# Kernel optimization log

Hardware: AMD Instinct MI355X
Metric: run time of the kernel (lower is better)

## Reference

```python
"""One inference step of a hybrid decoder trunk (DEPTH layers) serving prompt and sample requests.

Each layer: pre-RMSNorm -> ONE combined input projection whose columns are split into
  attention head group: q, k, v (N_HEADS_A x HEAD_DIM each) + SiLU gate (W_A)
  RG-LRU channel group: recurrent input (W_R) + SiLU gate (W_R)
Attention branch: causal dilated sliding-window attention, every head runs the three
(window, dilation) patterns (128,1), (512,4), (2048,16) with T5 relative bias; the three
pattern outputs are merged per position/head weighted by their softmax denominators.
RG-LRU branch: causal depthwise conv (width 4) -> block-diagonal gates -> RG-LRU scan.
Each branch: RMSNorm, times SiLU(gate); concatenated -> ONE output projection -> residual.
Final RMSNorm after the last layer.

Inputs: x_prompt (BATCH, SEQ, D_MODEL); x_sample (DEC_BATCH, DEC_SEQ, D_MODEL);
  cache_win_k, cache_win_v (DEPTH, DEC_BATCH, WB, N_HEADS_A, HEAD_DIM), WB = min(WINDOW_MAX, PAST_LEN)
  state_conv (DEPTH, DEC_BATCH, CONV_W-1, W_R); state_lru (DEPTH, DEC_BATCH, W_R); weights.
Outputs tuple:
  y_prompt (BATCH, SEQ, D_MODEL), y_sample (DEC_BATCH, DEC_SEQ, D_MODEL),
  new_win_k_prompt, new_win_v_prompt (DEPTH, BATCH, min(WINDOW_MAX, SEQ), N_HEADS_A, HEAD_DIM),
  new_conv_prompt (DEPTH, BATCH, CONV_W-1, W_R), new_lru_prompt (DEPTH, BATCH, W_R),
  new_win_k_sample, new_win_v_sample (DEPTH, DEC_BATCH, WB, N_HEADS_A, HEAD_DIM),
  new_conv_sample (DEPTH, DEC_BATCH, CONV_W-1, W_R), new_lru_sample (DEPTH, DEC_BATCH, W_R).
"""
import math
import jax, jax.numpy as jnp
from jax import lax

D_MODEL = 1024
BATCH = 8
SEQ = 2048
DEPTH = 1
DEC_BATCH = 32
DEC_SEQ = 8
PAST_LEN = 16384

HEAD_DIM = 64
N_HEADS_A = 16
W_A = N_HEADS_A * HEAD_DIM
W_R = D_MODEL
N_LRU_BLOCKS = 16
LRU_BLOCK = W_R // N_LRU_BLOCKS
D_MIX = W_A + W_R
D_PROJ = 4 * W_A + 2 * W_R
CONV_W = 4
LRU_C = 8.0
DILATIONS = (1, 4, 16)
N_STEPS = 128
WINDOW_MAX = 2048
BLOCK = 128
N_BUCKETS = 32
MAX_EXACT = 16
MAX_DISTANCE = 2048
EPS = 1e-6
SCALE = HEAD_DIM ** -0.5
NEG_INF = -1e30


def rmsnorm(x, g):
    xf = x.astype(jnp.float32)
    y = xf * lax.rsqrt(jnp.mean(xf * xf, axis=-1, keepdims=True) + EPS)
    return (y * g.astype(jnp.float32)).astype(x.dtype)


def t5_bucket(dist):
    nf = jnp.maximum(dist, 1).astype(jnp.float32)
    large = MAX_EXACT + (jnp.log(nf / MAX_EXACT) / math.log(MAX_DISTANCE / MAX_EXACT)
                         * (N_BUCKETS - MAX_EXACT)).astype(jnp.int32)
    large = jnp.minimum(large, N_BUCKETS - 1)
    return jnp.where(dist < MAX_EXACT, dist, large)


def dilated_band_prompt(q, k, v, rel_bias, dil):
    """Full-sequence causal dilated window: gather positions by stride into dil
    subsequences, then banded blocks (previous + current block) per subsequence.
    q,k,v: (B, L, H, Dh) -> o (B, L, H, Dh), lse (B, L, H)."""
    B, L, H, Dh = q.shape
    span = dil * BLOCK
    Lp = -(-L // span) * span
    nb = Lp // span

    def to_sub(x):
        x = jnp.pad(x, ((0, 0), (0, Lp - L), (0, 0), (0, 0)))
        x = x.reshape(B, Lp // dil, dil, H, Dh).transpose(0, 2, 1, 3, 4)
        return x.reshape(B, dil, nb, BLOCK, H, Dh)

    qs, ks, vs = to_sub(q), to_sub(k), to_sub(v)

    def with_prev(x):
        prev = jnp.pad(x, ((0, 0), (0, 0), (1, 0), (0, 0), (0, 0), (0, 0)))[:, :, :nb]
        return jnp.concatenate([prev, x], axis=3)

    kb, vb = with_prev(ks), with_prev(vs)
    i = jnp.arange(BLOCK)[:, None]
    j = jnp.arange(2 * BLOCK)[None, :]
    diff = i - j + BLOCK
    band = (diff >= 0) & (diff <= N_STEPS)
    first = (jnp.arange(nb) > 0)[:, None, None] | (j >= BLOCK)[None]
    valid = band[None] & first
    bias = rel_bias[t5_bucket(jnp.maximum(diff, 0) * dil)].transpose(2, 0, 1)
    logits = jnp.einsum('brnqhd,brnkhd->brnhqk', qs, kb).astype(jnp.float32) * SCALE
    logits = logits + bias.astype(jnp.float32)
    logits = jnp.where(valid[None, None, :, None], logits, NEG_INF)
    lse = jax.nn.logsumexp(logits, axis=-1)
    p = jnp.exp(logits - lse[..., None]).astype(v.dtype)
    o = jnp.einsum('brnhqk,brnkhd->brnqhd', p, vb)
    o = o.reshape(B, dil, Lp // dil, H, Dh).transpose(0, 2, 1, 3, 4).reshape(B, Lp, H, Dh)[:, :L]
    lse = lse.transpose(0, 1, 2, 4, 3).reshape(B, dil, Lp // dil, H)
    lse = lse.transpose(0, 2, 1, 3).reshape(B, Lp, H)[:, :L]
    return o, lse


def dilated_gather_sample(q, k_ctx, v_ctx, rel_bias, dil, q_start):
    """Decode-step dilated window: gather keys at distances 0, dil, ..., N_STEPS*dil.
    q: (B, T, H, Dh); k_ctx, v_ctx: (B, C, H, Dh); query t sits at ctx index q_start + t."""
    T = q.shape[1]
    steps = jnp.arange(N_STEPS + 1)
    idx = q_start + jnp.arange(T)[:, None] - dil * steps[None, :]
    valid = idx >= 0
    idx_c = jnp.maximum(idx, 0)
    kg = k_ctx[:, idx_c]
    vg = v_ctx[:, idx_c]
    bias = rel_bias[t5_bucket(dil * steps)].T[:, None, :]
    logits = jnp.einsum('bthd,btshd->bhts', q, kg).astype(jnp.float32) * SCALE
    logits = logits + bias.astype(jnp.float32)
    logits = jnp.where(valid[None, None], logits, NEG_INF)
    lse = jax.nn.logsumexp(logits, axis=-1)
    p = jnp.exp(logits - lse[..., None]).astype(v_ctx.dtype)
    o = jnp.einsum('bhts,btshd->bthd', p, vg)
    return o, lse.transpose(0, 2, 1)


def mixer_layer(x, k_past, v_past, conv_past, h_past, rel_bias, norm_in, w_in, norm_attn,
                norm_lru, conv_w, conv_b, w_gate_x, b_gate_x, w_gate_a, b_gate_a, lru_param, w_out):
    B, T, _ = x.shape
    h = rmsnorm(x, norm_in)
    proj = h @ w_in
    q, k, v, g_a, x_r, g_r = jnp.split(
        proj, [W_A, 2 * W_A, 3 * W_A, 4 * W_A, 4 * W_A + W_R], axis=-1)
    q = q.reshape(B, T, N_HEADS_A, HEAD_DIM)
    k = k.reshape(B, T, N_HEADS_A, HEAD_DIM)
    v = v.reshape(B, T, N_HEADS_A, HEAD_DIM)

    if k_past is None:
        outs = [dilated_band_prompt(q, k, v, rel_bias, d) for d in DILATIONS]
        nkeep = min(WINDOW_MAX, T)
        new_k, new_v = k[:, -nkeep:], v[:, -nkeep:]
    else:
        wb = k_past.shape[1]
        k_ctx = jnp.concatenate([k_past, k], axis=1)
        v_ctx = jnp.concatenate([v_past, v], axis=1)
        outs = [dilated_gather_sample(q, k_ctx, v_ctx, rel_bias, d, wb) for d in DILATIONS]
        new_k, new_v = k_ctx[:, -wb:], v_ctx[:, -wb:]
    lses = jnp.stack([o_l[1] for o_l in outs], axis=0)
    wts = jax.nn.softmax(lses, axis=0)
    o_att = jnp.sum(wts[..., None] * jnp.stack([o_l[0] for o_l in outs], axis=0).astype(jnp.float32), axis=0)
    o_att = o_att.astype(x.dtype).reshape(B, T, W_A)
    y_att = rmsnorm(o_att, norm_attn) * jax.nn.silu(g_a)

    xpad = jnp.concatenate([conv_past.astype(x_r.dtype), x_r], axis=1)
    xc = conv_b + sum(conv_w[tap] * xpad[:, tap:tap + T] for tap in range(CONV_W))
    new_conv = xpad[:, -(CONV_W - 1):]
    xb = xc.reshape(B, T, N_LRU_BLOCKS, LRU_BLOCK)
    gate_x = jax.nn.sigmoid(jnp.einsum('bthi,hij->bthj', xb, w_gate_x).reshape(B, T, W_R) + b_gate_x)
    gate_a = jax.nn.sigmoid(jnp.einsum('bthi,hij->bthj', xb, w_gate_a).reshape(B, T, W_R) + b_gate_a)
    log_a = -LRU_C * gate_a.astype(jnp.float32) * jax.nn.softplus(-lru_param.astype(jnp.float32))
    a = jnp.exp(log_a)
    bx = jnp.sqrt(-jnp.expm1(2.0 * log_a)) * (gate_x * xc).astype(jnp.float32)

    def step(hc, ab):
        a_t, b_t = ab
        hc = a_t * hc + b_t
        return hc, hc

    h_last, hs = lax.scan(step, h_past.astype(jnp.float32),
                          (a.transpose(1, 0, 2), bx.transpose(1, 0, 2)))
    o_lru = hs.transpose(1, 0, 2).astype(x.dtype)
    y_lru = rmsnorm(o_lru, norm_lru) * jax.nn.silu(g_r)

    y = x + jnp.concatenate([y_att, y_lru], axis=-1) @ w_out
    return y, new_k, new_v, new_conv, h_last.astype(h_past.dtype)


def setup_inputs(seed: int = 0) -> dict:
    key = jax.random.key(seed)
    ks = jax.random.split(key, 20)
    wb = min(WINDOW_MAX, PAST_LEN)
    nrm = jax.random.normal
    a0 = jax.random.uniform(ks[16], (DEPTH, W_R), minval=0.9, maxval=0.999)
    s = a0 ** (1.0 / LRU_C)
    return {
        'x_prompt': nrm(ks[0], (BATCH, SEQ, D_MODEL), jnp.float32),
        'x_sample': nrm(ks[1], (DEC_BATCH, DEC_SEQ, D_MODEL), jnp.float32),
        'cache_win_k': nrm(ks[2], (DEPTH, DEC_BATCH, wb, N_HEADS_A, HEAD_DIM), jnp.float32),
        'cache_win_v': nrm(ks[3], (DEPTH, DEC_BATCH, wb, N_HEADS_A, HEAD_DIM), jnp.float32),
        'state_conv': nrm(ks[4], (DEPTH, DEC_BATCH, CONV_W - 1, W_R), jnp.float32),
        'state_lru': 0.5 * nrm(ks[5], (DEPTH, DEC_BATCH, W_R), jnp.float32),
        'rel_bias': 0.1 * nrm(ks[6], (N_BUCKETS, N_HEADS_A), jnp.float32),
        'norm_in': 1.0 + 0.01 * nrm(ks[7], (DEPTH, D_MODEL), jnp.float32),
        'w_in': nrm(ks[8], (DEPTH, D_MODEL, D_PROJ), jnp.float32) * D_MODEL ** -0.5,
        'norm_attn': 1.0 + 0.01 * nrm(ks[9], (DEPTH, W_A), jnp.float32),
        'norm_lru': 1.0 + 0.01 * nrm(ks[10], (DEPTH, W_R), jnp.float32),
        'conv_w': nrm(ks[11], (DEPTH, CONV_W, W_R), jnp.float32) * CONV_W ** -0.5,
        'conv_b': 0.01 * nrm(ks[12], (DEPTH, W_R), jnp.float32),
        'w_gate_x': nrm(ks[13], (DEPTH, N_LRU_BLOCKS, LRU_BLOCK, LRU_BLOCK), jnp.float32) * LRU_BLOCK ** -0.5,
        'b_gate_x': 0.01 * nrm(ks[14], (DEPTH, W_R), jnp.float32),
        'w_gate_a': nrm(ks[15], (DEPTH, N_LRU_BLOCKS, LRU_BLOCK, LRU_BLOCK), jnp.float32) * LRU_BLOCK ** -0.5,
        'b_gate_a': 0.01 * nrm(ks[17], (DEPTH, W_R), jnp.float32),
        'lru_param': jnp.log(s) - jnp.log1p(-s),
        'w_out': nrm(ks[18], (DEPTH, D_MIX, D_MODEL), jnp.float32) * D_MIX ** -0.5,
        'norm_final': 1.0 + 0.01 * nrm(ks[19], (D_MODEL,), jnp.float32),
    }


def reference(x_prompt, x_sample, cache_win_k, cache_win_v, state_conv, state_lru, rel_bias,
              norm_in, w_in, norm_attn, norm_lru, conv_w, conv_b, w_gate_x, b_gate_x,
              w_gate_a, b_gate_a, lru_param, w_out, norm_final):
    xp, xs = x_prompt, x_sample
    kp_l, vp_l, cp_l, hp_l = [], [], [], []
    ks_l, vs_l, cs_l, hs_l = [], [], [], []
    for l in range(DEPTH):
        layer_w = (rel_bias, norm_in[l], w_in[l], norm_attn[l], norm_lru[l], conv_w[l], conv_b[l],
                   w_gate_x[l], b_gate_x[l], w_gate_a[l], b_gate_a[l], lru_param[l], w_out[l])
        conv0 = jnp.zeros((xp.shape[0], CONV_W - 1, W_R), xp.dtype)
        h0 = jnp.zeros((xp.shape[0], W_R), state_lru.dtype)
        xp, kp, vp, cp, hp = mixer_layer(xp, None, None, conv0, h0, *layer_w)
        xs, ks_, vs_, cs_, hs_ = mixer_layer(xs, cache_win_k[l], cache_win_v[l], state_conv[l],
                                             state_lru[l], *layer_w)
        kp_l.append(kp); vp_l.append(vp); cp_l.append(cp); hp_l.append(hp)
        ks_l.append(ks_); vs_l.append(vs_); cs_l.append(cs_); hs_l.append(hs_)
    y_prompt = rmsnorm(xp, norm_final)
    y_sample = rmsnorm(xs, norm_final)
    return (y_prompt, y_sample,
            jnp.stack(kp_l), jnp.stack(vp_l), jnp.stack(cp_l), jnp.stack(hp_l),
            jnp.stack(ks_l), jnp.stack(vs_l), jnp.stack(cs_l), jnp.stack(hs_l))
```

## Files before the change

kernel.hip:

```cpp
#include <hip/hip_runtime.h>
#include <hip/hip_bf16.h>
#include <cstdio>
#include <cstdint>
#include <cmath>

#ifndef MK_N_LAUNCHES
#define MK_N_LAUNCHES 1
#endif

constexpr int DM = 1024, NBATCH = 8, SEQ = 2048, DECB = 32, DECT = 8, WBK = 2048, NHEAD = 16, HDIM = 64;
constexpr int MP = NBATCH * SEQ;
constexpr int MS = DECB * DECT;
constexpr int MT = MP + MS;
constexpr int NPROJ = 6144, DMIX = 2048;
constexpr float EPS = 1e-6f;
constexpr float LOG2E = 1.4426950408889634f;
constexpr float QSCALE = 0.125f * LOG2E;
constexpr size_t O_YP = 0, O_YS = 16777216, O_KP = 17039360, O_VP = 33816576, O_CP = 50593792, O_LP = 50618368,
                 O_KS = 50626560, O_VS = 117735424, O_CS = 184844288, O_LS = 184942592;
constexpr size_t MiB = 1u << 20;
constexpr size_t WS_CTL = 0, CTL_ZERO_BYTES = 1 * MiB;
constexpr size_t WS_WIN = 2 * MiB;
constexpr size_t WS_WOUT = 14 * MiB;
constexpr size_t WS_WG = 18 * MiB;
constexpr size_t WS_TAB = 19 * MiB;
constexpr size_t WS_XN = 32 * MiB;
constexpr size_t WS_P = 66 * MiB;
constexpr size_t WS_Y = 261 * MiB;
constexpr size_t WS_SSQ = 326 * MiB;
constexpr size_t WS_SPO = 330 * MiB;
constexpr size_t WS_SPM = 339 * MiB;
constexpr size_t WS_END = 341 * MiB;
constexpr size_t PREG = (size_t)MT * 1024;
constexpr int TAB_BT = 0, TAB_LA0 = 16 * 3 * 132;

namespace pg8 {
#define PG8_LAS __attribute__((address_space(3)))
typedef unsigned short bf16_t;
typedef short bf16x8 __attribute__((ext_vector_type(8)));
typedef float f32x4 __attribute__((ext_vector_type(4)));
typedef unsigned u32x4 __attribute__((ext_vector_type(4)));
constexpr int BM = 256, BK = 64, HALF = 128, HTB = HALF * BK * 2  , STAGE_BYTES = 8 * HTB, NXCD = 8, WGM = 8;

__host__ __device__ __forceinline__ int lds_byte(int r, int c) { const int st = (r >> 4) * 2 + (c >> 5), rr = r & 15, cc = c & 31, ob = rr * 64 + cc * 2; return st * 1024 + (ob ^ (((ob >> 9) & 1) << 5)); }
__host__ __device__ __forceinline__ void stage_rc(int b, int& R, int& C) { const int st = b / 1024, sb = b % 1024, swz = sb ^ (((sb >> 9) & 1) << 5); R = (st >> 1) * 16 + swz / 64; C = (st & 1) * 32 + (swz % 64) / 2; }
__host__ __device__ __forceinline__ int perm32(int rho) { const int n = rho >> 4, i = rho & 15; return 8 * (i >> 2) + 4 * n + (i & 3); }

struct Unit { int pm, pn; };
struct Gemm { const bf16_t* A; const bf16_t* Bt; int M, N, K; };

struct StaticOrder {
    int nM, nN, nwg, G, c;
    __host__ __device__ void init(int M, int N, int G_, int c_) { nM = M / BM; nN = N / BM; nwg = nM * nN; G = G_; c = c_; }
    __host__ __device__ bool next(int i, Unit& u) const {
        const long L = (long)i * G + c; if (L >= nwg) return false;
        int wgid = (int)L; { const int q = nwg / NXCD, r = nwg % NXCD, xcd = wgid % NXCD, off = wgid / NXCD; wgid = (xcd < r ? xcd * (q + 1) : r * (q + 1) + (xcd - r) * q) + off; }
        const int nig = WGM * nN, gid = wgid / nig, fm = gid * WGM, gsz = (nM - fm) < WGM ? (nM - fm) : WGM;
        u.pm = fm + ((wgid % nig) % gsz); u.pn = (wgid % nig) / gsz; return true;
    }
    __device__ __forceinline__ void a_ready(const Unit&) const {}
    __device__ __forceinline__ void done(const Unit&) const {}
};

__device__ __forceinline__ unsigned cvt_pk_bf16(float lo, float hi) { unsigned r; asm volatile("v_cvt_pk_bf16_f32 %0, %1, %2" : "=v"(r) : "v"(lo), "v"(hi)); return r; }

struct EpiProj {
    static constexpr bool PERM = true, AFTER_DRAIN = false, MID = false;
    bf16_t* P; float* out;
    __device__ __forceinline__ void mid(f32x4 (&)[2][2][4][2], int, int, int) const {}
    __device__ __forceinline__ void operator()(const f32x4 (&acc)[2][2][4][2], const Unit& u, int ui, int wr, int wc, int fr, int fq) const {
        const int t = u.pn >> 2;
        const int colr = (u.pn & 3) * BM + wc * 32 + 8 * fq;
        const float sc = (t == 0) ? QSCALE : 1.f;
        bf16_t* base = P + (size_t)t * PREG;
        const bool smp = (u.pm == (MP / BM));
        float* fo = nullptr;
        if (t == 1) fo = out + (smp ? O_KS : O_KP); else if (t == 2) fo = out + (smp ? O_VS : O_VP);
        const int row0 = u.pm * BM + wr * 64 + fr;
#pragma unroll
        for (int ai = 0; ai < 2; ++ai)
#pragma unroll
            for (int m = 0; m < 4; ++m) {
                const int row = row0 + ai * HALF + m * 16;
                bf16_t* rowp = base + (size_t)row * 1024 + colr;
                size_t frow = (size_t)row;
                if (smp) { const int sr = row - MP; frow = (size_t)(sr >> 3) * 2048 + 2040 + (sr & 7); }
#pragma unroll
                for (int bj = 0; bj < 2; ++bj) {
                    const f32x4 a0 = acc[ai][bj][m][0], a1 = acc[ai][bj][m][1];
                    u32x4 w; w.x = cvt_pk_bf16(a0[0] * sc, a0[1] * sc); w.y = cvt_pk_bf16(a0[2] * sc, a0[3] * sc); w.z = cvt_pk_bf16(a1[0] * sc, a1[1] * sc); w.w = cvt_pk_bf16(a1[2] * sc, a1[3] * sc);
                    *(u32x4*)(rowp + bj * HALF) = w;
                    if (fo) { float* fp = fo + frow * 1024 + colr + bj * HALF; *(f32x4*)fp = a0; *(f32x4*)(fp + 4) = a1; }
                }
            }
    }
};

struct EpiOut {
    static constexpr bool PERM = false, AFTER_DRAIN = false, MID = true;
    const float* xp; const float* xs; float* out; const PG8_LAS float* rs;
    __device__ __forceinline__ void mid(f32x4 (&acc)[2][2][4][2], int ui, int wr, int fr) const {
        const PG8_LAS float* t = rs + (ui & 1) * 512;
#pragma unroll
        for (int ai = 0; ai < 2; ++ai)
#pragma unroll
            for (int m = 0; m < 4; ++m) { const float f = t[(ai * HALF + wr * 64 + m * 16 + fr) * 2];
#pragma unroll
                for (int bj = 0; bj < 2; ++bj)
#pragma unroll
                    for (int n = 0; n < 2; ++n) acc[ai][bj][m][n] = acc[ai][bj][m][n] * f; }
    }
    __device__ __forceinline__ void operator()(const f32x4 (&acc)[2][2][4][2], const Unit& u, int ui, int wr, int wc, int fr, int fq) const {
        const PG8_LAS float* t = rs + (ui & 1) * 512;
        const bool smp = (u.pm == (MP / BM));
        const int col0 = u.pn * BM + wc * 32 + 4 * fq;
#pragma unroll
        for (int ai = 0; ai < 2; ++ai)
#pragma unroll
            for (int m = 0; m < 4; ++m) {
                const int rl = ai * HALF + wr * 64 + m * 16 + fr, row = u.pm * BM + rl;
                const float f = t[rl * 2 + 1];
                const float* xr = smp ? xs + (size_t)(row - MP) * 1024 : xp + (size_t)row * 1024;
                float* orow = out + (size_t)row * 1024;
#pragma unroll
                for (int bj = 0; bj < 2; ++bj)
#pragma unroll
                    for (int n = 0; n < 2; ++n) { const int c = col0 + bj * HALF + n * 16; const f32x4 xv = *(const f32x4*)(xr + c); *(f32x4*)(orow + c) = xv + acc[ai][bj][m][n] * f; }
            }
    }
};

template <class Epi, class Sched, bool ALIGN_EPI = false, bool SP2 = false>
__device__ __forceinline__ void gemm_phase(PG8_LAS unsigned char* lds, const Gemm g, const Sched& S, const Epi& E) {
    const int tid = threadIdx.x, wid = __builtin_amdgcn_readfirstlane(tid >> 6), lane = tid & 63, wr = wid >> 2, wc = wid & 3, fr = lane & 15, fq = lane >> 4;
    const int K = g.K, nt = K / BK;
    unsigned voffA[2], voffB[2];
#pragma unroll
    for (int i = 0; i < 2; ++i) { int R, C; stage_rc(tid * 16 + i * 8192, R, C); const int Rb = Epi::PERM ? ((R & ~31) + perm32(R & 31)) : R;
        voffA[i] = (unsigned)(R * K + C) * 2u; voffB[i] = (unsigned)(Rb * K + C) * 2u; }
    const size_t kstep = (size_t)(BK * 2);
    const size_t hstep = (size_t)HALF * K * 2;
    const size_t tstep = 2 * hstep;
    const unsigned ldsw = (unsigned)wid * 1024u;
    const int aoff = lds_byte(wr * 64 + fr, fq * 8), boff = lds_byte(wc * 32 + fr, fq * 8);
#define PG8_SA(b, h) (((b) * 2 + (h)) * HTB)
#define PG8_SB(b, h) ((4 + (b) * 2 + (h)) * HTB)
#define PG8_STAGE(bufoff, gbase, voff) do { _Pragma("unroll") for (int _i = 0; _i < 2; ++_i) \
        __builtin_amdgcn_global_load_lds((const unsigned*)((const char*)(gbase) + (voff)[_i]), (PG8_LAS unsigned*)(lds + (bufoff) + ldsw + _i * 8192), 16, 0, 0); } while (0)
#define PG8_LDA(dst, b, h) do { _Pragma("unroll") for (int m = 0; m < 4; ++m) _Pragma("unroll") for (int k = 0; k < 2; ++k) dst[m][k] = *(const PG8_LAS bf16x8*)(lds + PG8_SA(b, h) + aoff + m * 2048 + k * 1024); } while (0)
#define PG8_LDB(dst, b, h) do { _Pragma("unroll") for (int n = 0; n < 2; ++n) _Pragma("unroll") for (int k = 0; k < 2; ++k) dst[n][k] = *(const PG8_LAS bf16x8*)(lds + PG8_SB(b, h) + boff + n * 2048 + k * 1024); } while (0)
#define PG8_MMA(ai, bj, At, Bt) do { __builtin_amdgcn_s_setprio(1); _Pragma("unroll") for (int m = 0; m < 4; ++m) _Pragma("unroll") for (int n = 0; n < 2; ++n) _Pragma("unroll") for (int k = 0; k < 2; ++k) \
        acc[ai][bj][m][n] = __builtin_amdgcn_mfma_f32_16x16x32_bf16(Bt[n][k], At[m][k], acc[ai][bj][m][n], 0, 0, 0); __builtin_amdgcn_s_setprio(0); } while (0)
#define PG8_WAIT_V(n) asm volatile("s_waitcnt vmcnt(" #n ")" ::: "memory")
#define PG8_WAIT_L(n) asm volatile("s_waitcnt lgkmcnt(" #n ")" ::: "memory")
#define PG8_BAR __builtin_amdgcn_s_barrier()
#define PG8_SCHED __builtin_amdgcn_sched_barrier(0)
    Unit cur, nxt; int ui = 0;
    if (!S.next(0, cur)) return;
    f32x4 acc[2][2][4][2];
#pragma unroll
    for (int a = 0; a < 2; ++a)
#pragma unroll
        for (int b = 0; b < 2; ++b)
#pragma unroll
            for (int m = 0; m < 4; ++m)
#pragma unroll
                for (int n = 0; n < 2; ++n) acc[a][b][m][n] = (f32x4){0.f, 0.f, 0.f, 0.f};
    bf16x8 At[4][2], B0[2][2], B1[2][2];
    const char* cA = (const char*)g.A + (size_t)cur.pm * tstep; const char* cB = (const char*)g.Bt + (size_t)cur.pn * tstep;
    S.a_ready(cur);
    if constexpr (SP2) {
        PG8_STAGE(PG8_SB(0, 0), cB, voffB); PG8_STAGE(PG8_SB(0, 1), cB + hstep, voffB); PG8_STAGE(PG8_SA(0, 0), cA, voffA); PG8_STAGE(PG8_SA(0, 1), cA + hstep, voffA);
        if (wr == 1) PG8_BAR;
        PG8_WAIT_V(2); PG8_BAR;
        PG8_STAGE(PG8_SB(1, 0), cB + kstep, voffB); PG8_STAGE(PG8_SA(1, 0), cA + kstep, voffA); PG8_STAGE(PG8_SB(1, 1), cB + hstep + kstep, voffB);
        PG8_WAIT_V(6); PG8_BAR;
    } else {
        PG8_STAGE(PG8_SB(0, 0), cB, voffB); PG8_STAGE(PG8_SA(0, 0), cA, voffA); PG8_STAGE(PG8_SB(0, 1), cB + hstep, voffB); PG8_STAGE(PG8_SA(0, 1), cA + hstep, voffA);
        if (wr == 1) PG8_BAR;
        PG8_WAIT_V(4); PG8_BAR;
        PG8_STAGE(PG8_SB(1, 0), cB + kstep, voffB); PG8_STAGE(PG8_SA(1, 0), cA + kstep, voffA); PG8_STAGE(PG8_SB(1, 1), cB + hstep + kstep, voffB);
        PG8_WAIT_V(6); PG8_BAR;
    }
    for (;;) {
        const bool has_next = S.next(ui + 1, nxt);
        const char* nA = has_next ? (const char*)g.A + (size_t)nxt.pm * tstep : cA; const char* nB = has_next ? (const char*)g.Bt + (size_t)nxt.pn * tstep : cB;
        for (int t = 0; t < nt; t += 2) {
            if constexpr (Epi::MID) { if (t == (nt >> 1)) E.mid(acc, ui, wr, fr); }
            const bool last = (t == nt - 2);
            const char* a1 = cA + (size_t)(t + 1) * kstep;
            const char* a2 = last ? nA : cA + (size_t)(t + 2) * kstep; const char* b2 = last ? nB : cB + (size_t)(t + 2) * kstep;
            const char* a3 = a2 + kstep; const char* b3 = b2 + kstep;
            if (last && has_next) S.a_ready(nxt);
            if constexpr (SP2) {
            PG8_LDB(B0, 0, 0); PG8_LDB(B1, 0, 1); PG8_SCHED; PG8_LDA(At, 0, 0); PG8_STAGE(PG8_SA(1, 1), a1 + hstep, voffA);
            PG8_WAIT_V(8); PG8_WAIT_L(0); PG8_BAR; PG8_MMA(0, 0, At, B0); PG8_MMA(0, 1, At, B1); PG8_BAR; PG8_SCHED;
            PG8_LDA(At, 0, 1); PG8_STAGE(PG8_SB(0, 0), b2, voffB); PG8_STAGE(PG8_SB(0, 1), b2 + hstep, voffB); PG8_STAGE(PG8_SA(0, 0), a2, voffA);
            PG8_WAIT_V(8); PG8_WAIT_L(0); PG8_BAR; PG8_MMA(1, 0, At, B0); PG8_MMA(1, 1, At, B1); PG8_BAR; PG8_SCHED;
            PG8_LDB(B0, 1, 0); PG8_LDB(B1, 1, 1); PG8_SCHED; PG8_LDA(At, 1, 0); PG8_STAGE(PG8_SA(0, 1), a2 + hstep, voffA);
            PG8_WAIT_V(8); PG8_WAIT_L(0); PG8_BAR; PG8_MMA(0, 0, At, B0); PG8_MMA(0, 1, At, B1); PG8_BAR; PG8_SCHED;
            PG8_LDA(At, 1, 1); PG8_STAGE(PG8_SB(1, 0), b3, voffB); PG8_STAGE(PG8_SB(1, 1), b3 + hstep, voffB); PG8_STAGE(PG8_SA(1, 0), a3, voffA);
            PG8_WAIT_V(8); PG8_WAIT_L(0); PG8_BAR; PG8_MMA(1, 0, At, B0); PG8_MMA(1, 1, At, B1); PG8_BAR; PG8_SCHED;
            } else {
            PG8_LDB(B0, 0, 0); PG8_SCHED; PG8_LDA(At, 0, 0); PG8_STAGE(PG8_SA(1, 1), a1 + hstep, voffA);
            PG8_WAIT_L(8); PG8_BAR; PG8_WAIT_L(0); PG8_MMA(0, 0, At, B0); PG8_BAR; PG8_SCHED;
            PG8_LDB(B1, 0, 1); PG8_STAGE(PG8_SB(0, 0), b2, voffB);
            PG8_BAR; PG8_WAIT_L(0); PG8_MMA(0, 1, At, B1); PG8_BAR;
            PG8_LDA(At, 0, 1); PG8_STAGE(PG8_SA(0, 0), a2, voffA);
            PG8_BAR; PG8_WAIT_L(0); PG8_MMA(1, 0, At, B0); PG8_BAR; PG8_SCHED;
            PG8_STAGE(PG8_SB(0, 1), b2 + hstep, voffB);
            PG8_WAIT_V(6); PG8_BAR; PG8_MMA(1, 1, At, B1); PG8_BAR;
            PG8_LDB(B0, 1, 0); PG8_SCHED; PG8_LDA(At, 1, 0); PG8_STAGE(PG8_SA(0, 1), a2 + hstep, voffA);
            PG8_WAIT_L(8); PG8_BAR; PG8_WAIT_L(0); PG8_MMA(0, 0, At, B0); PG8_BAR; PG8_SCHED;
            PG8_LDB(B1, 1, 1); PG8_STAGE(PG8_SB(1, 0), b3, voffB);
            PG8_BAR; PG8_WAIT_L(0); PG8_MMA(0, 1, At, B1); PG8_BAR;
            PG8_LDA(At, 1, 1); PG8_STAGE(PG8_SA(1, 0), a3, voffA);
            PG8_BAR; PG8_WAIT_L(0); PG8_MMA(1, 0, At, B0); PG8_BAR; PG8_SCHED;
            PG8_STAGE(PG8_SB(1, 1), b3 + hstep, voffB);
            PG8_WAIT_V(6); PG8_BAR; PG8_MMA(1, 1, At, B1); PG8_BAR;
            }
        }
        if constexpr (ALIGN_EPI) { if (wr == 0) PG8_BAR; }
        if constexpr (!Epi::AFTER_DRAIN) { E(acc, cur, ui, wr, wc, fr, fq); S.done(cur); }
        if (!has_next) break;
#pragma unroll
        for (int a = 0; a < 2; ++a)
#pragma unroll
            for (int b = 0; b < 2; ++b)
#pragma unroll
                for (int m = 0; m < 4; ++m)
#pragma unroll
                    for (int n = 0; n < 2; ++n) acc[a][b][m][n] = (f32x4){0.f, 0.f, 0.f, 0.f};
        cur = nxt; cA = nA; cB = nB; ++ui;
        if constexpr (ALIGN_EPI) { if (wr == 1) PG8_BAR; }
    }
    PG8_WAIT_V(0);
    if constexpr (!ALIGN_EPI) { if (wr == 0) PG8_BAR; }
    PG8_BAR;
    if constexpr (Epi::AFTER_DRAIN) { E.fused(acc, cur, wr, wc, fr, fq, lds, wid, lane); S.done(cur); }
#undef PG8_SA
#undef PG8_SB
#undef PG8_STAGE
#undef PG8_LDA
#undef PG8_LDB
#undef PG8_MMA
#undef PG8_WAIT_V
#undef PG8_WAIT_L
#undef PG8_BAR
#undef PG8_SCHED
}
}

#ifndef PG8_SP2
#define PG8_SP2 true
#endif
#ifndef PG8_ALIGN
#define PG8_ALIGN true
#endif

constexpr int NWAVES = 8;
constexpr int N_LAUNCHES = MK_N_LAUNCHES;
constexpr int PER_PHASE = 5;
constexpr int CW_TMO = 0, CW_CODE = 1;
constexpr int CW_BAR = 4096;
constexpr int CW_QA = 8192;
constexpr int CW_SCNT = 16384;
constexpr int RING_OFF = 0, RING_BYTES = 131072;
constexpr int LDSCTL_OFF = RING_BYTES, MISC_OFF = LDSCTL_OFF + 320;
constexpr int RS_OFF = RING_BYTES + 1024;
constexpr int LDS_BYTES = 147456;

#define GAS __attribute__((address_space(1)))
#define LAS __attribute__((address_space(3)))
typedef unsigned short bf16;
typedef unsigned v4u __attribute__((ext_vector_type(4)));
typedef unsigned v2u __attribute__((ext_vector_type(2)));
typedef float f32x4 __attribute__((ext_vector_type(4)));
typedef float f32x16 __attribute__((ext_vector_type(16)));
typedef short bf16x8 __attribute__((ext_vector_type(8)));
typedef short s16x4 __attribute__((ext_vector_type(4)));
typedef GAS unsigned gu32;
typedef GAS unsigned long long gu64;
#define RLX_AGENT __ATOMIC_RELAXED, __HIP_MEMORY_SCOPE_AGENT
#define LDS_WAIT() asm volatile("s_waitcnt lgkmcnt(0)" ::: "memory")
#define VM_WAIT() asm volatile("s_waitcnt vmcnt(0)" ::: "memory")
__device__ __forceinline__ unsigned f2bf(float f) { unsigned u = __builtin_bit_cast(unsigned, f); return (u + 0x7fffu + ((u >> 16) & 1u)) >> 16; }
__device__ __forceinline__ unsigned pk2(float lo, float hi) { return f2bf(lo) | (f2bf(hi) << 16); }
__device__ __forceinline__ float bflo(unsigned w) { return __builtin_bit_cast(float, w << 16); }
__device__ __forceinline__ float bfhi(unsigned w) { return __builtin_bit_cast(float, w & 0xffff0000u); }
__device__ __forceinline__ float bf1(unsigned short h) { return __builtin_bit_cast(float, (unsigned)h << 16); }
__device__ __forceinline__ float ex2(float x) { return __builtin_amdgcn_exp2f(x); }
__device__ __forceinline__ float lg2(float x) { return __builtin_amdgcn_logf(x); }
__device__ __forceinline__ float rcpf_(float x) { return __builtin_amdgcn_rcpf(x); }
__device__ __forceinline__ float sigmoidf_(float x) { return rcpf_(1.f + ex2(-x * LOG2E)); }
__device__ __forceinline__ float siluf_(float x) { return x * sigmoidf_(x); }

#define XB_TMO      128
#define XB_XCNT(j)  (256  + 64 * (j))
#define XB_XSUB(j)  (1280 + 64 * (j))
#define XB_XGEN(j)  (2304 + 64 * (j))
#define XB_TOP      3328
#define XB_TOPGEN   3392
#define XCD_BAR_WORDS 3456
#define XB_SPIN_CAP (1u << 18)

__device__ __forceinline__ unsigned xb_ld(unsigned* p)              { return __hip_atomic_load(p, __ATOMIC_RELAXED, __HIP_MEMORY_SCOPE_AGENT); }
__device__ __forceinline__ unsigned xb_add(unsigned* p, unsigned v) { return __hip_atomic_fetch_add(p, v, __ATOMIC_RELAXED, __HIP_MEMORY_SCOPE_AGENT); }
__device__ __forceinline__ unsigned xb_xcc_id() { return (unsigned)__builtin_amdgcn_s_getreg((3 << 11) | 20) & 0xFu; }
#define XB_SPIN(cond, bar) do { unsigned _sp = 0; while (cond) { __builtin_amdgcn_s_sleep(1); \
    if ((++_sp & 255u) == 0u) { if (xb_ld(&(bar)[XB_TMO])) break; if (_sp > XB_SPIN_CAP) { atomicAdd(&(bar)[XB_TMO], 1u); break; } } } } while (0)

struct XcdBarrier {
    unsigned* bar; unsigned x;
    volatile LAS unsigned* st;
};

__device__ __forceinline__ XcdBarrier xcd_barrier_post(unsigned* bar, volatile LAS unsigned* st) {
    XcdBarrier b; b.bar = bar; b.x = xb_xcc_id(); b.st = st;
    if (threadIdx.x == 0) (void)xb_add(&bar[XB_XCNT(b.x)], 1u);
    return b;
}
__device__ __forceinline__ void xcd_barrier_complete(unsigned* bar, unsigned x, unsigned& nloc, unsigned& nx) {
    const unsigned G = gridDim.x * gridDim.y * gridDim.z;
    unsigned sum, cnt, mine, sp = 0u;
    for (;;) {
        sum = 0u; cnt = 0u; mine = 0u;
#pragma unroll
        for (unsigned j = 0; j < 16; ++j) { const unsigned c = xb_ld(&bar[XB_XCNT(j)]); sum += c; cnt += (c > 0u) ? 1u : 0u; mine = (j == x) ? c : mine; }
        if (sum == G) break;
        __builtin_amdgcn_s_sleep(1);
        if ((++sp & 255u) == 0u) { if (xb_ld(&bar[XB_TMO])) break; if (sp > XB_SPIN_CAP) { atomicAdd(&bar[XB_TMO], 1u); break; } }
    }
    nloc = mine > 0u ? mine : 1u; nx = cnt > 0u ? cnt : 1u;
}

__device__ __forceinline__ void xcd_barrier(const XcdBarrier& b) {
    asm volatile("s_waitcnt vmcnt(0)" ::: "memory");
    __syncthreads();
    if (threadIdx.x == 0) {
        unsigned* bar = b.bar;
        __builtin_amdgcn_s_waitcnt(0);
        unsigned nloc = b.st[0], nx = b.st[1];
        if (nloc == 0u) { xcd_barrier_complete(bar, b.x, nloc, nx); b.st[0] = nloc; b.st[1] = nx; }
        const unsigned old = xb_add(&bar[XB_XSUB(b.x)], 1u);
        const unsigned gen = old / nloc;
        if (old + 1u == (gen + 1u) * nloc) {
            __builtin_amdgcn_fence(__ATOMIC_RELEASE, "agent");
            asm volatile("s_waitcnt vmcnt(0)" ::: "memory");
            const unsigned og = xb_add(&bar[XB_TOP], 1u);
            const unsigned tg = og / nx;
            if (og + 1u == (tg + 1u) * nx) xb_add(&bar[XB_TOPGEN], 1u);
            else XB_SPIN(xb_ld(&bar[XB_TOPGEN]) == tg, bar);
            __builtin_amdgcn_fence(__ATOMIC_ACQUIRE, "agent");
            xb_add(&bar[XB_XGEN(b.x)], 1u);
            asm volatile("s_waitcnt vmcnt(0)" ::: "memory");
        } else {
            XB_SPIN(xb_ld(&bar[XB_XGEN(b.x)]) == gen, bar);
            __builtin_amdgcn_fence(__ATOMIC_ACQUIRE, "agent");
            asm volatile("s_waitcnt vmcnt(0)" ::: "memory");
        }
    }
    __syncthreads();
}

struct Args { const float* in[20]; float* out; unsigned char* ws; int ph_lo, ph_hi, li, pad; };
struct Frame {
    LAS unsigned char* lds;
    volatile LAS unsigned* MISC;
    gu32* ctl;
    int tid, lane, wave;
    int vcu, G;
    float* out;
    unsigned char* ws;
};
__device__ __forceinline__ float wave_sum(float v) {
#pragma unroll
    for (int o = 1; o < 64; o <<= 1) v += __shfl_xor(v, o);
    return v;
}

__device__ __forceinline__ void p0_transpose_item(const float* W, int K, int N, bf16* WT, LAS float* scr, int item, int lane) {
    const int nblk = N / 32, kb = item / nblk, nb = item % nblk, k0 = 64 * kb, n0 = 32 * nb;
#pragma unroll 8
    for (int i = 0; i < 32; ++i) { const int kk = 2 * i + (lane >> 5); scr[kk * 33 + (lane & 31)] = W[(size_t)(k0 + kk) * N + n0 + (lane & 31)]; }
    LDS_WAIT(); asm volatile("" ::: "memory");
    const int c = lane & 7;
#pragma unroll
    for (int j = 0; j < 4; ++j) { const int n = (lane >> 3) + 8 * j; const LAS float* s = scr + (8 * c) * 33 + n;
        v4u o; o.x = pk2(s[0 * 33], s[1 * 33]); o.y = pk2(s[2 * 33], s[3 * 33]); o.z = pk2(s[4 * 33], s[5 * 33]); o.w = pk2(s[6 * 33], s[7 * 33]);
        *(GAS v4u*)(WT + (size_t)(n0 + n) * K + k0 + 8 * c) = o; }
    LDS_WAIT(); asm volatile("" ::: "memory");
}
__device__ __forceinline__ int t5_bucket(int d) {
    if (d < 16) return d;
    int b = 15;
    const int thr[16] = {16, 22, 30, 40, 54, 73, 99, 134, 182, 246, 332, 450, 609, 825, 1117, 1513};
#pragma unroll
    for (int i = 0; i < 16; ++i) b += (d >= thr[i]) ? 1 : 0;
    return b;
}
__device__ __forceinline__ void p0_prologue(Frame& F, const Args& A) {
    LAS float* scr = (LAS float*)(F.lds + RING_OFF + F.wave * 16384);
    const int gw = F.vcu * NWAVES + F.wave, NGW = F.G * NWAVES;
    constexpr int I_IN = (DM / 64) * (NPROJ / 32), I_OUT = (DMIX / 64) * (DM / 32), I_G = 16 * 2;
    constexpr int NITEMS = I_IN + I_OUT + 2 * I_G;
    bf16* WIN = (bf16*)(F.ws + WS_WIN); bf16* WOUT = (bf16*)(F.ws + WS_WOUT); bf16* WG = (bf16*)(F.ws + WS_WG);
    for (int it = gw; it < NITEMS; it += NGW) {
        int r = it;
        if (r < I_IN) { p0_transpose_item(A.in[8], DM, NPROJ, WIN, scr, r, F.lane); continue; } r -= I_IN;
        if (r < I_OUT) { p0_transpose_item(A.in[18], DMIX, DM, WOUT, scr, r, F.lane); continue; } r -= I_OUT;
        if (r < I_G) { const int blk = r >> 1; p0_transpose_item(A.in[13] + blk * 4096, 64, 64, WG + (blk * 2 + 0) * 4096, scr, r & 1, F.lane); continue; } r -= I_G;
        { const int blk = r >> 1; p0_transpose_item(A.in[15] + blk * 4096, 64, 64, WG + (blk * 2 + 1) * 4096, scr, r & 1, F.lane); }
    }
    bf16* XN = (bf16*)(F.ws + WS_XN);
    const GAS f32x4* gin = (const GAS f32x4*)A.in[7] + F.lane;
    for (int m = gw; m < MT; m += NGW) {
        const float* xrow = (m < MP) ? A.in[0] + (size_t)m * DM : A.in[1] + (size_t)(m - MP) * DM;
        const GAS f32x4* xr = (const GAS f32x4*)xrow + F.lane;
        f32x4 v[4]; float s = 0.f;
#pragma unroll
        for (int j = 0; j < 4; ++j) { v[j] = xr[64 * j]; s += (v[j].x * v[j].x + v[j].y * v[j].y) + (v[j].z * v[j].z + v[j].w * v[j].w); }
        const float rstd = 1.f / sqrtf(wave_sum(s) * (1.f / DM) + EPS);
        GAS unsigned long long* o8 = (GAS unsigned long long*)(XN + (size_t)m * DM) + F.lane;
#pragma unroll
        for (int j = 0; j < 4; ++j) { const f32x4 g = gin[64 * j];
            o8[64 * j] = (unsigned long long)pk2(v[j].x * rstd * g.x, v[j].y * rstd * g.y) | ((unsigned long long)pk2(v[j].z * rstd * g.z, v[j].w * rstd * g.w) << 32); }
    }
    float* TAB = (float*)(F.ws + WS_TAB);
    const int gt = F.vcu * (NWAVES * 64) + F.tid, NGT = F.G * NWAVES * 64;
    for (int i = gt; i < 16 * 3 * 132; i += NGT) {
        const int h = i / 396, rem = i % 396, p = rem / 132, s = rem % 132;
        const int sc = s > 128 ? 128 : s;
        TAB[TAB_BT + i] = A.in[6][t5_bucket(sc << (2 * p)) * 16 + h] * LOG2E;
    }
    for (int i = gt; i < 1024; i += NGT) {
        const float x = -A.in[17][i];
        TAB[TAB_LA0 + i] = -8.f * (fmaxf(x, 0.f) + log1pf(expf(-fabsf(x))));
    }
}


namespace att {
constexpr int A_ACCO = 0;
constexpr int A_ACCL = 32768;
constexpr int A_BT = 33792;
constexpr int A_WS = 35840;
constexpr int A_KV = 40960;
constexpr int A_END = A_KV + 8 * 8192;
constexpr float THR = 8.0f;
__device__ __forceinline__ int crow(int r, int hi) { return (r & 3) + 8 * (r >> 2) + 4 * hi; }
typedef short v4i16_t __attribute__((ext_vector_type(4)));
__device__ __forceinline__ s16x4 vtr(const LAS unsigned char* p) { return __builtin_bit_cast(s16x4, __builtin_amdgcn_ds_read_tr16_b64_v4i16((LAS v4i16_t*)p)); }
typedef float f32x2_t __attribute__((ext_vector_type(2))); typedef __bf16 bf16x2_t __attribute__((ext_vector_type(2)));
__device__ __forceinline__ unsigned cvtpk(float lo, float hi) { f32x2_t v = {lo, hi}; bf16x2_t b = __builtin_convertvector(v, bf16x2_t); return __builtin_bit_cast(unsigned, b); }

struct Geo { int dil, im, hb, res; };
__device__ __forceinline__ int tok_of(const Geo& g, int p0, int i) { return g.dil * (p0 + (i & g.im)) + g.res + ((i >> 4) & g.hb); }

struct WaveState { f32x16 o0, o1; float m, l; };

constexpr unsigned SEG4 = 2040u * 256u, N4 = 64u * SEG4;
struct BgCopy { unsigned cur, end; int pend0, pend1; f32x4 a0, a1, b0, b1; };
__device__ __forceinline__ const f32x4* bg_src(const float* ck, const float* cv, unsigned ix) { const unsigned zb = ix / SEG4, off = ix - zb * SEG4; return (const f32x4*)(((zb >> 5) ? cv : ck) + ((size_t)(zb & 31u) * 2048 + 8) * 1024) + off; }
__device__ __forceinline__ f32x4* bg_dst(float* out, unsigned ix) { const unsigned zb = ix / SEG4, off = ix - zb * SEG4; return (f32x4*)(out + ((zb >> 5) ? O_VS : O_KS) + (size_t)(zb & 31u) * 2048 * 1024) + off; }
#define BG_STORE4(c, p, x0, x1) do { if ((p) < (c).end) __builtin_nontemporal_store(x0, bg_dst(out, (p))); if ((p) + 64u < (c).end) __builtin_nontemporal_store(x1, bg_dst(out, (p) + 64u)); } while (0)
#define BG_LOAD4(c, p, x0, x1) do { if ((p) < (c).end) x0 = __builtin_nontemporal_load(bg_src(ck, cv, (p))); if ((p) + 64u < (c).end) x1 = __builtin_nontemporal_load(bg_src(ck, cv, (p) + 64u)); } while (0)
template <int SET> __device__ __forceinline__ void bg_step(BgCopy& c, const float* ck, const float* cv, float* out, int lane) {
    if (SET == 0) {
        if (c.pend0) { const unsigned p = (unsigned)c.pend0 - 1u + (unsigned)lane; BG_STORE4(c, p, c.a0, c.a1); c.pend0 = 0; }
        if (c.cur < c.end) { const unsigned p = c.cur + (unsigned)lane; BG_LOAD4(c, p, c.a0, c.a1); c.pend0 = (int)(c.cur + 1u); c.cur += 128u; }
    } else {
        if (c.pend1) { const unsigned p = (unsigned)c.pend1 - 1u + (unsigned)lane; BG_STORE4(c, p, c.b0, c.b1); c.pend1 = 0; }
        if (c.cur < c.end) { const unsigned p = c.cur + (unsigned)lane; BG_LOAD4(c, p, c.b0, c.b1); c.pend1 = (int)(c.cur + 1u); c.cur += 128u; }
    }
}
__device__ __forceinline__ void bg_flush(BgCopy& c, float* out, int lane) {
    if (c.pend0) { const unsigned p = (unsigned)c.pend0 - 1u + (unsigned)lane; BG_STORE4(c, p, c.a0, c.a1); c.pend0 = 0; }
    if (c.pend1) { const unsigned p = (unsigned)c.pend1 - 1u + (unsigned)lane; BG_STORE4(c, p, c.b0, c.b1); c.pend1 = 0; }
}

struct TileRegs { bf16x8 k[4]; v4u v[4]; };
__device__ __forceinline__ void tile_issue(TileRegs& t, const bf16* Kh, const bf16* Vh, const Geo& g, int kp0, int lane) {
    const int r32 = lane & 31, hi = lane >> 5;
    { const bf16* kr = Kh + (size_t)tok_of(g, kp0, r32) * 1024 + 8 * hi;
#pragma unroll
      for (int ks = 0; ks < 4; ++ks) t.k[ks] = *(const bf16x8*)(kr + 16 * ks); }
#pragma unroll
    for (int i = 0; i < 4; ++i) {
        const int row = 8 * i + (lane >> 3), cp = lane & 7;
        const int cv = cp ^ (((row >> 1) & 1) << 2);
        t.v[i] = *(const v4u*)(Vh + (size_t)tok_of(g, kp0, row) * 1024 + cv * 8);
    }
}

__device__ __forceinline__ void tile_compute(WaveState& st, const LAS unsigned char* Qw, const TileRegs& t, const Geo& g, int sbase,
                                             LAS unsigned char* Vw, LAS float* wsf, const LAS float* bt, int lane) {
    const int r32 = lane & 31, hi = lane >> 5;
#pragma unroll
    for (int i = 0; i < 4; ++i) *(LAS v4u*)(Vw + i * 1024 + lane * 16) = t.v[i];
    f32x16 S = {0.f, 0.f, 0.f, 0.f, 0.f, 0.f, 0.f, 0.f, 0.f, 0.f, 0.f, 0.f, 0.f, 0.f, 0.f, 0.f};
#pragma unroll
    for (int ks = 0; ks < 4; ++ks) { const bf16x8 qf = *(const LAS bf16x8*)(Qw + ks * 1024 + lane * 16); S = __builtin_amdgcn_mfma_f32_32x32x16_bf16(t.k[ks], qf, S, 0, 0, 0); }
    {
        const int sq = sbase + (r32 & g.im);
        const int qh = (r32 >> 4) & g.hb;
#pragma unroll
        for (int r = 0; r < 16; ++r) {
            const int kk = crow(r, hi);
            const int s = sq - (kk & g.im);
            const bool valid = ((unsigned)s <= 128u) && ((((kk >> 4) & g.hb)) == qh);
            const int sc = s < 0 ? 0 : (s > 128 ? 128 : s);
            const float v = S[r] + bt[sc];
            S[r] = valid ? v : -INFINITY;
        }
    }
    float mx = S[0];
#pragma unroll
    for (int r = 1; r < 16; ++r) mx = fmaxf(mx, S[r]);
    mx = fmaxf(mx, __shfl_xor(mx, 32));
    if (__any(mx > st.m + THR)) {
        const float mn = fmaxf(st.m, mx);
        const float al = ex2(st.m - mn);
        st.l *= al; st.m = mn;
        if (hi == 0) wsf[r32] = al;
        LDS_WAIT();
#pragma unroll
        for (int r = 0; r < 16; ++r) { const float f = wsf[crow(r, hi)]; st.o0[r] *= f; st.o1[r] *= f; }
    }
    float ps = 0.f;
#pragma unroll
    for (int r = 0; r < 16; ++r) { S[r] = ex2(S[r] - st.m); ps += S[r]; }
    st.l += ps;
    const int g16 = lane >> 4, i16 = lane & 15, q4 = i16 >> 2, p4 = i16 & 3;
    const LAS unsigned char* vb = Vw + (4 * hi + q4) * 128 + (((2 * (g16 & 1)) + (p4 >> 1)) << 4) + 8 * (p4 & 1);
    const int xo = (q4 >> 1) * 64;
#pragma unroll
    for (int ks = 0; ks < 2; ++ks) {
        v4u pw; pw.x = cvtpk(S[8 * ks + 0], S[8 * ks + 1]); pw.y = cvtpk(S[8 * ks + 2], S[8 * ks + 3]); pw.z = cvtpk(S[8 * ks + 4], S[8 * ks + 5]); pw.w = cvtpk(S[8 * ks + 6], S[8 * ks + 7]);
        const bf16x8 pa = __builtin_bit_cast(bf16x8, pw);
        const s16x4 a0 = vtr(vb + ks * 2048 + (0 ^ xo)), a1 = vtr(vb + ks * 2048 + 1024 + (0 ^ xo));
        const s16x4 b0 = vtr(vb + ks * 2048 + (64 ^ xo)), b1 = vtr(vb + ks * 2048 + 1024 + (64 ^ xo));
        const bf16x8 v0 = (bf16x8){a0[0], a0[1], a0[2], a0[3], a1[0], a1[1], a1[2], a1[3]};
        const bf16x8 v1 = (bf16x8){b0[0], b0[1], b0[2], b0[3], b1[0], b1[1], b1[2], b1[3]};
        st.o0 = __builtin_amdgcn_mfma_f32_32x32x16_bf16(pa, v0, st.o0, 0, 0, 0);
        st.o1 = __builtin_amdgcn_mfma_f32_32x32x16_bf16(pa, v1, st.o1, 0, 0, 0);
    }
}

__device__ __forceinline__ void merge(LAS unsigned char* base, const WaveState& st, int tl, bool first, bool keep_l, int w, int lane) {
    const int r32 = lane & 31, hi = lane >> 5;
    LAS float* wsf = (LAS float*)(base + A_WS) + w * 128;
    LAS float* accL = (LAS float*)(base + A_ACCL);
    LAS unsigned short* accO = (LAS unsigned short*)(base + A_ACCO);
    const float lt = st.l + __shfl_xor(st.l, 32);
    const float lse = st.m + lg2(lt);
    const float rl = rcpf_(lt);
    float wA = 0.f, wB = rl, lnew = lse;
    if (!first) { const float la = accL[tl]; const float M = fmaxf(la, lse); const float ea = ex2(la - M), eb = ex2(lse - M); const float sm = ea + eb; lnew = M + lg2(sm); const float inv = rcpf_(sm); wA = ea * inv; wB = eb * inv * rl; }
    if (hi == 0) { wsf[r32] = wA; wsf[32 + r32] = wB; ((LAS int*)wsf)[64 + r32] = tl; if (keep_l) accL[tl] = lnew; }
    LDS_WAIT();
#pragma unroll
    for (int r = 0; r < 16; ++r) {
        const int q = crow(r, hi);
        const float a = wsf[q], b = wsf[32 + q]; const int tq = ((LAS int*)wsf)[64 + q];
        LAS unsigned short* p0 = accO + tq * 64 + r32;
        float n0 = b * st.o0[r], n1 = b * st.o1[r];
        if (!first) { n0 += a * bf1(p0[0]); n1 += a * bf1(p0[32]); }
        p0[0] = (unsigned short)f2bf(n0); p0[32] = (unsigned short)f2bf(n1);
    }
}

__device__ __forceinline__ void attn_unit(Frame& F, const Args& A, int b, int h, int J, BgCopy& bg) {
    LAS unsigned char* base = F.lds + RING_OFF;
    const int lane = F.lane, w = F.wave, r32 = lane & 31, hi = lane >> 5;
    const bf16* P = (const bf16*)(F.ws + WS_P);
    const size_t rowb = (size_t)b * SEQ;
    const bf16* Qh = P + 0 * PREG + rowb * 1024 + h * 64;
    const bf16* Kh = P + 1 * PREG + rowb * 1024 + h * 64;
    const bf16* Vh = P + 2 * PREG + rowb * 1024 + h * 64;
    { const float* TAB = (const float*)(F.ws + WS_TAB) + TAB_BT + h * 396; LAS float* bt = (LAS float*)(base + A_BT);
      if (F.tid < 396) bt[F.tid] = TAB[F.tid]; }
    __syncthreads();
    LAS unsigned char* Vw0 = base + A_KV + w * 8192;
    LAS unsigned char* Qw = Vw0 + 4096;
    const float* cck = A.in[2]; const float* ccv = A.in[3];
    LAS float* wsf = (LAS float*)(base + A_WS) + w * 128;
#pragma unroll 1
    for (int pat = 0; pat < 3; ++pat) {
        Geo g; int qp0, tl;
        if (pat == 0)      { g.dil = 16; g.im = 15; g.hb = 1; g.res = 2 * w;  qp0 = 16 * J;                 tl = 16 * (r32 & 15) + 2 * w + (r32 >> 4); }
        else if (pat == 1) { g.dil = 4;  g.im = 31; g.hb = 0; g.res = w & 3;  qp0 = 64 * J + 32 * (w >> 2); tl = 4 * (32 * (w >> 2) + r32) + (w & 3); }
        else               { g.dil = 1;  g.im = 31; g.hb = 0; g.res = 0;      qp0 = 256 * J + 32 * w;       tl = 32 * w + r32; }
        const LAS float* bt = (const LAS float*)(base + A_BT) + (2 - pat) * 132;
        { const bf16* qrow = Qh + (size_t)tok_of(g, qp0, r32) * 1024 + 8 * hi;
#pragma unroll
          for (int ks = 0; ks < 4; ++ks) { const bf16x8 qv = *(const bf16x8*)(qrow + 16 * ks); *(LAS bf16x8*)(Qw + ks * 1024 + lane * 16) = qv; } }
        WaveState st; st.m = -INFINITY; st.l = 0.f;
#pragma unroll
        for (int r = 0; r < 16; ++r) { st.o0[r] = 0.f; st.o1[r] = 0.f; }
        int kp, kend, kstep, sb;
        if (pat == 0) { kp = 0; kend = 16 * J; kstep = 16; sb = 16 * J; }
        else { kp = qp0 - 128; kend = qp0; kstep = 32; sb = 128; if (kp < 0) { sb += kp; kp = 0; } }
        TileRegs ta, tb;
        tile_issue(ta, Kh, Vh, g, kp, lane);
#pragma unroll 1
        for (;;) {
            bool more = (kp + kstep <= kend);
            if (more) tile_issue(tb, Kh, Vh, g, kp + kstep, lane);
            bg_step<0>(bg, cck, ccv, F.out, lane);
            tile_compute(st, Qw, ta, g, sb, Vw0, wsf, bt, lane);
            if (!more) break;
            kp += kstep; sb -= kstep;
            more = (kp + kstep <= kend);
            if (more) tile_issue(ta, Kh, Vh, g, kp + kstep, lane);
            bg_step<1>(bg, cck, ccv, F.out, lane);
            tile_compute(st, Qw, tb, g, sb, Vw0, wsf, bt, lane);
            if (!more) break;
            kp += kstep; sb -= kstep;
        }
        merge(base, st, tl, pat == 0, pat < 2, w, lane);
        if (pat < 2) __syncthreads();
    }
    LDS_WAIT(); asm volatile("" ::: "memory");
    const int c8 = lane & 7;
    const LAS unsigned char* accO = base + A_ACCO;
    const bf16* GA = P + 3 * PREG; bf16* Y = (bf16*)(F.ws + WS_Y); float* SSQ = (float*)(F.ws + WS_SSQ);
    const float* nw = A.in[9] + h * 64 + 8 * c8;
    const f32x4 nw0 = *(const f32x4*)nw, nw1 = *(const f32x4*)(nw + 4);
#pragma unroll
    for (int i = 0; i < 4; ++i) {
        const int tloc = 32 * w + 8 * i + (lane >> 3);
        const size_t m = rowb + 256 * J + tloc;
        const v4u ov = *(const LAS v4u*)(accO + tloc * 128 + c8 * 16);
        const v4u gv = *(const v4u*)(GA + m * 1024 + h * 64 + 8 * c8);
        float o[8] = {bflo(ov.x), bfhi(ov.x), bflo(ov.y), bfhi(ov.y), bflo(ov.z), bfhi(ov.z), bflo(ov.w), bfhi(ov.w)};
        float gg[8] = {bflo(gv.x), bfhi(gv.x), bflo(gv.y), bfhi(gv.y), bflo(gv.z), bfhi(gv.z), bflo(gv.w), bfhi(gv.w)};
        float ss = 0.f;
#pragma unroll
        for (int k = 0; k < 8; ++k) ss += o[k] * o[k];
        ss += __shfl_xor(ss, 1); ss += __shfl_xor(ss, 2); ss += __shfl_xor(ss, 4);
        if (c8 == 0) SSQ[m * 32 + h] = ss;
        float y[8];
#pragma unroll
        for (int k = 0; k < 8; ++k) y[k] = o[k] * siluf_(gg[k]) * (k < 4 ? nw0[k] : nw1[k - 4]);
        v4u yo; yo.x = pk2(y[0], y[1]); yo.y = pk2(y[2], y[3]); yo.z = pk2(y[4], y[5]); yo.w = pk2(y[6], y[7]);
        *(v4u*)(Y + m * 2048 + h * 64 + 8 * c8) = yo;
    }
    __syncthreads();
}
}


namespace lru {
constexpr int TC = 64;
constexpr int L_XCS = 0;
constexpr int L_AB = 16384;
constexpr int L_HS = 81920;
constexpr int L_CW = 114688;
typedef float f32x2_t __attribute__((ext_vector_type(2)));
__device__ __forceinline__ void unpack8(const v4u a, float (&x)[8]) { x[0] = bflo(a.x); x[1] = bfhi(a.x); x[2] = bflo(a.y); x[3] = bfhi(a.y); x[4] = bflo(a.z); x[5] = bfhi(a.z); x[6] = bflo(a.w); x[7] = bfhi(a.w); }

__device__ __forceinline__ void lru_unit(Frame& F, const Args& A, int cb, int R0, int nrows, int TSEG, bool smp, int bidx0) {
    LAS unsigned char* base = F.lds + RING_OFF;
    const int tid = F.tid, w = F.wave;
    const bf16* P = (const bf16*)(F.ws + WS_P);
    const bf16* XR = P + 4 * PREG + cb * 64; const bf16* GR = P + 5 * PREG + cb * 64;
    bf16* Y = (bf16*)(F.ws + WS_Y) + 1024 + cb * 64; float* SSQ = (float*)(F.ws + WS_SSQ);
    const float* TAB = (const float*)(F.ws + WS_TAB);
    const int ch0 = cb * 64;
    const int nchunk = nrows / TC;
    { LAS float* cl = (LAS float*)(base + L_CW); if (tid < 384) { const int k = tid >> 6, c = tid & 63; cl[tid] = (k < 4) ? A.in[11][k * 1024 + ch0 + c] : (k == 4 ? A.in[12][ch0 + c] : A.in[10][ch0 + c]); } }
    __syncthreads();
#define LRU_BAR() do { asm volatile("s_waitcnt lgkmcnt(0)" ::: "memory"); __builtin_amdgcn_s_barrier(); asm volatile("" ::: "memory"); } while (0)
#define LRU_GLOAD(co, rbase) do { _Pragma("unroll") for (int k = 0; k < 4; ++k) gl[k] = *(const v4u*)(GR + ((size_t)R0 + (co) * TC + (rbase) + (lane >> 3) + 8 * k) * 1024 + c8); } while (0)
#define LRU_OUT(co, rbase) do { const LAS float* hs = (const LAS float*)(base + L_HS + ((co) & 1) * 16384); \
        _Pragma("unroll") for (int k = 0; k < 4; ++k) { const int row = (rbase) + (lane >> 3) + 8 * k; const size_t m = (size_t)R0 + (co) * TC + row; \
            const f32x4 h0 = *(const LAS f32x4*)(hs + row * 64 + c8), h1 = *(const LAS f32x4*)(hs + row * 64 + c8 + 4); \
            float g[8]; unpack8(gl[k], g); const float hv[8] = {h0[0], h0[1], h0[2], h0[3], h1[0], h1[1], h1[2], h1[3]}; float y[8], ss = 0.f; \
            _Pragma("unroll") for (int j = 0; j < 8; ++j) { ss += hv[j] * hv[j]; y[j] = hv[j] * siluf_(g[j]) * cwl[320 + j]; } \
            ss += __shfl_xor(ss, 1); ss += __shfl_xor(ss, 2); ss += __shfl_xor(ss, 4); \
            if ((lane & 7) == 0) SSQ[m * 32 + 16 + cb] = ss; \
            v4u y0; y0.x = pk2(y[0], y[1]); y0.y = pk2(y[2], y[3]); y0.z = pk2(y[4], y[5]); y0.w = pk2(y[6], y[7]); \
            *(v4u*)(Y + m * 2048 + c8) = y0; } } while (0)
    if (w == 0) {
      int ln = F.lane; asm volatile("" : "+v"(ln));
      const int lane = ln, c8 = 8 * (lane & 7);
      const LAS float* cwl = (const LAS float*)(base + L_CW) + c8;
      v4u gl[4];
      LRU_GLOAD(0, 32);
      float hcar = 0.f;
      for (int i = -2; i <= nchunk; ++i) {
        if (i >= 0 && i < nchunk) {
            const LAS f32x2_t* ab = (const LAS f32x2_t*)(base + L_AB + (i & 1) * 32768);
            LAS float* hs = (LAS float*)(base + L_HS + (i & 1) * 16384);
            if (!smp) {
#pragma unroll 16
                for (int r = 0; r < TC; ++r) { const f32x2_t v = ab[r * 64 + lane]; hcar = v.x * hcar + v.y; hs[r * 64 + lane] = hcar; }
                if (i == nchunk - 1) F.out[O_LP + (size_t)bidx0 * 1024 + ch0 + lane] = hcar;
            } else {
                float hnext = A.in[5][(size_t)(i * 8) * 1024 + ch0 + lane];
#pragma unroll 1
                for (int sg = 0; sg < 8; ++sg) {
                    hcar = hnext;
                    if (sg < 7) hnext = A.in[5][(size_t)(i * 8 + sg + 1) * 1024 + ch0 + lane];
#pragma unroll
                    for (int r8 = 0; r8 < 8; ++r8) { const int r = sg * 8 + r8; const f32x2_t v = ab[r * 64 + lane]; hcar = v.x * hcar + v.y; hs[r * 64 + lane] = hcar; }
                    F.out[O_LS + (size_t)(i * 8 + sg) * 1024 + ch0 + lane] = hcar;
                }
            }
        }
        const int co = i - 1;
        if (co >= 0 && co < nchunk) { LRU_OUT(co, 32); if (co + 1 < nchunk) LRU_GLOAD(co + 1, 32); }
        LRU_BAR();
      }
    } else if (w <= 4) {
      int ln = F.lane; asm volatile("" : "+v"(ln));
      const int lane = ln;
      bf16x8 wb[2][4][2]; float bgx[4], bga[4], la0[4];
      { const bf16* WG = (const bf16*)(F.ws + WS_WG) + (size_t)cb * 2 * 4096;
#pragma unroll
        for (int g = 0; g < 2; ++g)
#pragma unroll
            for (int n = 0; n < 4; ++n)
#pragma unroll
                for (int ks = 0; ks < 2; ++ks) wb[g][n][ks] = *(const bf16x8*)(WG + g * 4096 + (16 * n + (lane & 15)) * 64 + 32 * ks + 8 * (lane >> 4));
#pragma unroll
        for (int n = 0; n < 4; ++n) { const int cg = ch0 + 16 * n + (lane & 15); bgx[n] = A.in[14][cg]; bga[n] = A.in[16][cg]; la0[n] = TAB[TAB_LA0 + cg] * LOG2E; } }
      for (int i = -2; i <= nchunk; ++i) {
        const int c = i + 1;
        if (c >= 0 && c < nchunk) {
            const LAS unsigned char* xs = base + L_XCS + (c & 1) * 8192;
            LAS f32x2_t* ab = (LAS f32x2_t*)(base + L_AB + (c & 1) * 32768);
            const int arow = 16 * (w - 1) + (lane & 15), g4 = lane >> 4, sw = (arow >> 1) & 7;
            bf16x8 af[2];
#pragma unroll
            for (int ks = 0; ks < 2; ++ks) af[ks] = *(const LAS bf16x8*)(xs + arow * 128 + (((4 * ks + g4) ^ sw) << 4));
#pragma unroll
            for (int n = 0; n < 4; ++n) {
                f32x4 ax = {0.f, 0.f, 0.f, 0.f}, aa = {0.f, 0.f, 0.f, 0.f};
#pragma unroll
                for (int ks = 0; ks < 2; ++ks) { ax = __builtin_amdgcn_mfma_f32_16x16x32_bf16(af[ks], wb[0][n][ks], ax, 0, 0, 0); aa = __builtin_amdgcn_mfma_f32_16x16x32_bf16(af[ks], wb[1][n][ks], aa, 0, 0, 0); }
                const int cl = 16 * n + (lane & 15);
#pragma unroll
                for (int rg = 0; rg < 4; ++rg) {
                    const int row = 16 * (w - 1) + 4 * g4 + rg;
                    const float xc = bf1(*(const LAS unsigned short*)(xs + row * 128 + ((((cl >> 3) ^ ((row >> 1) & 7))) << 4) + (cl & 7) * 2));
                    const float gx = sigmoidf_(ax[rg] + bgx[n]), ga = sigmoidf_(aa[rg] + bga[n]);
                    const float a = ex2(ga * la0[n]);
                    const float mult = sqrtf(fmaxf(1.f - a * a, 0.f));
                    ab[row * 64 + cl] = (f32x2_t){a, mult * gx * xc};
                }
            }
        }
        LRU_BAR();
      }
    } else if (w <= 6) {
      int t6 = tid - 320; asm volatile("" : "+v"(t6));
      const int q4 = t6 >> 3, c8 = 8 * (t6 & 7);
      const LAS float* cwl = (const LAS float*)(base + L_CW) + c8;
      v4u xl[7];
#define LRU_XLOAD(cc) do { _Pragma("unroll") for (int k = 0; k < 7; ++k) { int rs = (cc) * TC + 4 * q4 - 3 + k; rs = rs < 0 ? 0 : rs; xl[k] = *(const v4u*)(XR + ((size_t)R0 + rs) * 1024 + c8); } } while (0)
      LRU_XLOAD(0);
      for (int i = -2; i <= nchunk; ++i) {
        const int cc = i + 2;
        if (cc < nchunk) {
            LAS unsigned char* xs = base + L_XCS + (cc & 1) * 8192;
            const int rr0 = cc * TC + 4 * q4;
            float xv[7][8];
#pragma unroll
            for (int k = 0; k < 7; ++k) unpack8(xl[k], xv[k]);
            if (cc + 1 < nchunk) LRU_XLOAD(cc + 1);
            if (!smp) { if (rr0 == 0) {
#pragma unroll
                    for (int k = 0; k < 3; ++k)
#pragma unroll
                        for (int j = 0; j < 8; ++j) xv[k][j] = 0.f; } }
            else if ((rr0 & 4) == 0) {
                const float* cp = A.in[4] + (size_t)(rr0 >> 3) * 3 * 1024 + ch0 + c8;
#pragma unroll
                for (int k = 0; k < 3; ++k) { const f32x4 c0 = *(const f32x4*)(cp + k * 1024), c1 = *(const f32x4*)(cp + k * 1024 + 4);
                    xv[k][0] = c0[0]; xv[k][1] = c0[1]; xv[k][2] = c0[2]; xv[k][3] = c0[3]; xv[k][4] = c1[0]; xv[k][5] = c1[1]; xv[k][6] = c1[2]; xv[k][7] = c1[3]; }
            }
#pragma unroll
            for (int r = 0; r < 4; ++r) {
                const int row = 4 * q4 + r, rr = rr0 + r;
                float xc[8];
#pragma unroll
                for (int j = 0; j < 8; ++j) xc[j] = cwl[256 + j] + cwl[j] * xv[r][j] + cwl[64 + j] * xv[r + 1][j] + cwl[128 + j] * xv[r + 2][j] + cwl[192 + j] * xv[r + 3][j];
                const int tin = smp ? (rr & 7) : rr;
                if (tin >= TSEG - 3) { float* co = F.out + (smp ? O_CS : O_CP) + ((size_t)(smp ? (rr >> 3) : bidx0) * 3 + (tin - (TSEG - 3))) * 1024 + ch0 + c8;
                    *(f32x4*)(co) = (f32x4){xv[r + 3][0], xv[r + 3][1], xv[r + 3][2], xv[r + 3][3]}; *(f32x4*)(co + 4) = (f32x4){xv[r + 3][4], xv[r + 3][5], xv[r + 3][6], xv[r + 3][7]}; }
                v4u s0; s0.x = pk2(xc[0], xc[1]); s0.y = pk2(xc[2], xc[3]); s0.z = pk2(xc[4], xc[5]); s0.w = pk2(xc[6], xc[7]);
                *(LAS v4u*)(xs + row * 128 + ((((t6 & 7)) ^ ((row >> 1) & 7)) << 4)) = s0;
            }
        }
        LRU_BAR();
      }
#undef LRU_XLOAD
    } else {
      int ln = F.lane; asm volatile("" : "+v"(ln));
      const int lane = ln, c8 = 8 * (lane & 7);
      const LAS float* cwl = (const LAS float*)(base + L_CW) + c8;
      v4u gl[4];
      LRU_GLOAD(0, 0);
      for (int i = -2; i <= nchunk; ++i) {
        const int co = i - 1;
        if (co >= 0 && co < nchunk) { LRU_OUT(co, 0); if (co + 1 < nchunk) LRU_GLOAD(co + 1, 0); }
        LRU_BAR();
      }
    }
#undef LRU_GLOAD
#undef LRU_OUT
#undef LRU_BAR
}
}

__device__ __forceinline__ void copy_phase(Frame& F, const Args& A, att::BgCopy& bg) {
    const float* ck = A.in[2]; const float* cv = A.in[3];
    const int lane = F.lane;
    att::bg_flush(bg, F.out, lane);
    for (unsigned i0 = bg.cur + (unsigned)lane; i0 < bg.end; i0 += 512u) {
        f32x4 v[8];
#pragma unroll
        for (int u = 0; u < 8; ++u) { const unsigned ix = i0 + 64u * u; if (ix < bg.end) v[u] = __builtin_nontemporal_load(att::bg_src(ck, cv, ix)); }
#pragma unroll
        for (int u = 0; u < 8; ++u) { const unsigned ix = i0 + 64u * u; if (ix < bg.end) __builtin_nontemporal_store(v[u], att::bg_dst(F.out, ix)); }
    }
    bg.cur = bg.end;
}

namespace smp {
__device__ __forceinline__ void unit(Frame& F, const Args& A, int b, int g) {
    const int t = F.wave, lane = F.lane;
    const int m = MP + b * 8 + t;
    const bf16* P = (const bf16*)(F.ws + WS_P);
    const float* TAB = (const float*)(F.ws + WS_TAB) + TAB_BT;
    float* SPO = (float*)(F.ws + WS_SPO); float* SPM = (float*)(F.ws + WS_SPM); float* SPL = SPM + 32 * 8 * 8 * 16;
    float q[4][4];
#pragma unroll
    for (int i = 0; i < 4; ++i) { const v2u qv = *(const v2u*)(P + (size_t)m * 1024 + 256 * i + 4 * lane); q[i][0] = bflo(qv.x); q[i][1] = bfhi(qv.x); q[i][2] = bflo(qv.y); q[i][3] = bfhi(qv.y); }
    float mr[4], l[4], o[4][4];
#pragma unroll
    for (int i = 0; i < 4; ++i) { mr[i] = -INFINITY; l[i] = 0.f; o[i][0] = o[i][1] = o[i][2] = o[i][3] = 0.f; }
    const int e0 = 49 * g, e1 = (e0 + 49 < 387) ? e0 + 49 : 387;
    const float* ck = A.in[2] + (size_t)b * 2048 * 1024; const float* cv = A.in[3] + (size_t)b * 2048 * 1024;
    const float* nk = F.out + O_KS + (size_t)b * 2048 * 1024; const float* nv = F.out + O_VS + (size_t)b * 2048 * 1024;
#define SMP_ROWPTR(e_, kr_, vr_) const int p_##kr_ = (e_) / 129, s_##kr_ = (e_) - 129 * p_##kr_; const int j_##kr_ = 2048 + t - (s_##kr_ << (2 * p_##kr_)); \
        const float* kr_ = (j_##kr_ < 2048) ? ck + (size_t)j_##kr_ * 1024 : nk + (size_t)(j_##kr_ - 8) * 1024; \
        const float* vr_ = (j_##kr_ < 2048) ? cv + (size_t)j_##kr_ * 1024 : nv + (size_t)(j_##kr_ - 8) * 1024;
#define SMP_LOAD(K4, V4, e_) do { SMP_ROWPTR(e_, kr, vr) _Pragma("unroll") for (int i = 0; i < 4; ++i) { K4[i] = *(const f32x4*)(kr + 256 * i + 4 * lane); V4[i] = *(const f32x4*)(vr + 256 * i + 4 * lane); } } while (0)
#define SMP_PROC(K4, V4, e_) do { const int p = (e_) / 129, s = (e_) - 129 * p; \
        _Pragma("unroll") for (int i = 0; i < 4; ++i) { \
            float d = K4[i][0] * q[i][0] + K4[i][1] * q[i][1] + K4[i][2] * q[i][2] + K4[i][3] * q[i][3]; \
            d += __shfl_xor(d, 1); d += __shfl_xor(d, 2); d += __shfl_xor(d, 4); d += __shfl_xor(d, 8); \
            const int hd = 4 * i + (lane >> 4); \
            const float s2 = d + TAB[hd * 396 + p * 132 + s]; \
            const float mn = fmaxf(mr[i], s2), al = ex2(mr[i] - mn), pp = ex2(s2 - mn); \
            l[i] = l[i] * al + pp; mr[i] = mn; \
            _Pragma("unroll") for (int k = 0; k < 4; ++k) o[i][k] = o[i][k] * al + pp * V4[i][k]; } } while (0)
    {
        f32x4 ka[4], va[4], kb[4], vb[4];
        SMP_LOAD(ka, va, e0);
#pragma unroll 1
        for (int e = e0; e < e1; e += 2) {
            if (e + 1 < e1) SMP_LOAD(kb, vb, e + 1);
            SMP_PROC(ka, va, e);
            if (e + 2 < e1) SMP_LOAD(ka, va, e + 2);
            if (e + 1 < e1) SMP_PROC(kb, vb, e + 1);
        }
    }
#undef SMP_ROWPTR
#undef SMP_LOAD
#undef SMP_PROC
    const size_t pi = ((size_t)(b * 8 + g) * 8 + t);
#pragma unroll
    for (int i = 0; i < 4; ++i) {
        *(f32x4*)(SPO + pi * 1024 + 256 * i + 4 * lane) = (f32x4){o[i][0], o[i][1], o[i][2], o[i][3]};
        if ((lane & 15) == 0) { const int hd = 4 * i + (lane >> 4); SPM[pi * 16 + hd] = mr[i]; SPL[pi * 16 + hd] = l[i]; }
    }
    VM_WAIT(); __syncthreads();
    if (F.tid == 0) {
        __builtin_amdgcn_fence(__ATOMIC_RELEASE, "agent");
        asm volatile("s_waitcnt vmcnt(0)" ::: "memory");
        const unsigned old = __hip_atomic_fetch_add((unsigned*)(F.ctl + CW_SCNT + 64 * b), 1u, __ATOMIC_RELAXED, __HIP_MEMORY_SCOPE_AGENT);
        const unsigned last = (old == 7u) ? 1u : 0u;
        if (last) { __builtin_amdgcn_fence(__ATOMIC_ACQUIRE, "agent"); asm volatile("s_waitcnt vmcnt(0)" ::: "memory"); }
        F.MISC[16] = last;
    }
    __syncthreads();
    const bool last = F.MISC[16] != 0u;
    __syncthreads();
    if (!last) return;
    float M[4], L[4], O[4][4];
#pragma unroll
    for (int i = 0; i < 4; ++i) { M[i] = -INFINITY; L[i] = 0.f; O[i][0] = O[i][1] = O[i][2] = O[i][3] = 0.f; }
    for (int gg = 0; gg < 8; ++gg) { const size_t pj = ((size_t)(b * 8 + gg) * 8 + t);
#pragma unroll
        for (int i = 0; i < 4; ++i) M[i] = fmaxf(M[i], SPM[pj * 16 + 4 * i + (lane >> 4)]); }
    for (int gg = 0; gg < 8; ++gg) { const size_t pj = ((size_t)(b * 8 + gg) * 8 + t);
#pragma unroll
        for (int i = 0; i < 4; ++i) { const int hd = 4 * i + (lane >> 4); const float wgt = ex2(SPM[pj * 16 + hd] - M[i]); L[i] += SPL[pj * 16 + hd] * wgt;
            const f32x4 ov = *(const f32x4*)(SPO + pj * 1024 + 256 * i + 4 * lane);
#pragma unroll
            for (int k = 0; k < 4; ++k) O[i][k] += ov[k] * wgt; } }
    bf16* Y = (bf16*)(F.ws + WS_Y); float* SSQ = (float*)(F.ws + WS_SSQ);
#pragma unroll
    for (int i = 0; i < 4; ++i) {
        const float rl = 1.f / L[i]; float ov[4], ss = 0.f;
#pragma unroll
        for (int k = 0; k < 4; ++k) { ov[k] = O[i][k] * rl; ss += ov[k] * ov[k]; }
        ss += __shfl_xor(ss, 1); ss += __shfl_xor(ss, 2); ss += __shfl_xor(ss, 4); ss += __shfl_xor(ss, 8);
        const int col = 256 * i + 4 * lane;
        if ((lane & 15) == 0) SSQ[(size_t)m * 32 + 4 * i + (lane >> 4)] = ss;
        const v2u gv = *(const v2u*)(P + 3 * PREG + (size_t)m * 1024 + col);
        const f32x4 nw = *(const f32x4*)(A.in[9] + col);
        const float g0 = bflo(gv.x), g1 = bfhi(gv.x), g2 = bflo(gv.y), g3 = bfhi(gv.y);
        v2u yo; yo.x = pk2(ov[0] * siluf_(g0) * nw[0], ov[1] * siluf_(g1) * nw[1]); yo.y = pk2(ov[2] * siluf_(g2) * nw[2], ov[3] * siluf_(g3) * nw[3]);
        *(v2u*)(Y + (size_t)m * 2048 + col) = yo;
    }
}
}


__device__ __forceinline__ void final_norm(Frame& F, const Args& A) {
    const int gw = F.vcu * NWAVES + F.wave, NGW = F.G * NWAVES;
    const GAS f32x4* gf = (const GAS f32x4*)A.in[19] + F.lane;
    for (int m = gw; m < MT; m += NGW) {
        GAS f32x4* zr = (GAS f32x4*)(F.out + (size_t)m * DM) + F.lane;
        f32x4 v[4]; float s = 0.f;
#pragma unroll
        for (int j = 0; j < 4; ++j) { v[j] = zr[64 * j]; s += (v[j].x * v[j].x + v[j].y * v[j].y) + (v[j].z * v[j].z + v[j].w * v[j].w); }
        const float rstd = 1.f / sqrtf(wave_sum(s) * (1.f / DM) + EPS);
#pragma unroll
        for (int j = 0; j < 4; ++j) { const f32x4 g = gf[64 * j]; zr[64 * j] = (f32x4){v[j].x * rstd * g.x, v[j].y * rstd * g.y, v[j].z * rstd * g.z, v[j].w * rstd * g.w}; }
    }
}

__global__ void __launch_bounds__(NWAVES * 64, 2) fwd_kernel(Args args) {
    extern __shared__ __attribute__((aligned(16))) unsigned char lds[];
    Frame F;
    F.lds = (LAS unsigned char*)lds;
    F.MISC = (volatile LAS unsigned*)(F.lds + MISC_OFF);
    F.tid = threadIdx.x; F.lane = F.tid & 63; F.wave = __builtin_amdgcn_readfirstlane(F.tid >> 6);
    F.G = gridDim.x; { const int bx = blockIdx.x; F.vcu = (F.G % 8 == 0) ? (bx % 8) * (F.G / 8) + bx / 8 : bx; }
    F.out = args.out; F.ws = args.ws;
    F.ctl = (gu32*)(args.ws + WS_CTL);
    for (int u = F.tid; u < (LDS_BYTES - LDSCTL_OFF) / 4; u += NWAVES * 64) ((LAS unsigned*)(F.lds + LDSCTL_OFF))[u] = 0u;
    __syncthreads();
    XcdBarrier bar; bar.bar = (unsigned*)(F.ctl + CW_BAR); bar.x = 0; bar.st = nullptr;
    if (N_LAUNCHES != PER_PHASE) bar = xcd_barrier_post((unsigned*)(F.ctl + CW_BAR), F.MISC + 8);
#define GRID_BAR() do { if (N_LAUNCHES != PER_PHASE) xcd_barrier(bar); } while (0)
    const int lo = args.ph_lo, hi = args.ph_hi;
#ifndef PHASE_MASK
#define PHASE_MASK 0xff
#endif
#define IN(k) (((PHASE_MASK >> (k)) & 1) && lo <= (k) && (k) < hi)
#define BOTH(k) (IN(k) && IN((k) + 1))

    if (IN(0)) { p0_prologue(F, args); if (BOTH(0)) GRID_BAR(); }

    if (IN(1)) {
        pg8::Gemm g{(const pg8::bf16_t*)(F.ws + WS_XN), (const pg8::bf16_t*)(F.ws + WS_WIN), MT, NPROJ, DM};
        pg8::StaticOrder S; S.init(MT, NPROJ, F.G, (int)blockIdx.x);
        pg8::EpiProj E{(pg8::bf16_t*)(F.ws + WS_P), F.out};
        pg8::gemm_phase<pg8::EpiProj, pg8::StaticOrder, PG8_ALIGN, PG8_SP2>(F.lds + RING_OFF, g, S, E);
        if (BOTH(1)) GRID_BAR();
    }

    if (IN(2)) {
#ifndef P2_MASK
#define P2_MASK 15
#endif
        if (P2_MASK & 1) for (int u = F.vcu; u < 144; u += F.G) {
            if (u < 128) lru::lru_unit(F, args, u & 15, (u >> 4) * SEQ, SEQ, SEQ, false, u >> 4);
            else lru::lru_unit(F, args, u - 128, MP, MS, DECT, true, 0);
        }
        att::BgCopy bg;
        { const unsigned per = (att::N4 + (unsigned)F.G - 1u) / (unsigned)F.G, lo = (unsigned)F.vcu * per, hi = (lo + per < att::N4) ? lo + per : att::N4;
          const unsigned pw = (((hi - lo) + 7u) / 8u + 127u) & ~127u;
          unsigned c0 = lo + (unsigned)F.wave * pw, c1 = c0 + pw; if (c0 > hi) c0 = hi; if (c1 > hi) c1 = hi;
          bg.cur = (P2_MASK & 8) ? c0 : c1; bg.end = c1; bg.pend0 = 0; bg.pend1 = 0; }
        if (P2_MASK & 2) {
            const unsigned myq = xb_xcc_id() & 7u;
            for (unsigned qi = 0; qi < 8u; ++qi) {
                const unsigned q = (myq + qi) & 7u;
                for (;;) {
                    if (F.tid == 0) F.MISC[17] = __hip_atomic_fetch_add((unsigned*)(F.ctl + CW_QA + 64 * q), 1u, __ATOMIC_RELAXED, __HIP_MEMORY_SCOPE_AGENT);
                    __syncthreads();
                    const unsigned idx = F.MISC[17];
                    __syncthreads();
                    if (idx >= 128u) break;
                    const int J = 7 - (int)(idx >> 4), bh = (int)(q * 16u + (idx & 15u));
                    att::attn_unit(F, args, bh >> 4, bh & 15, J, bg);
                }
            }
        }
        if (P2_MASK & 4) for (int u = F.vcu; u < 256; u += F.G) smp::unit(F, args, u >> 3, u & 7);
        if (P2_MASK & 8) copy_phase(F, args, bg);
        if (BOTH(2)) GRID_BAR();
    }

    if (IN(3)) {
        pg8::Gemm g{(const pg8::bf16_t*)(F.ws + WS_Y), (const pg8::bf16_t*)(F.ws + WS_WOUT), MT, DM, DMIX};
        pg8::StaticOrder S; S.init(MT, DM, F.G, (int)blockIdx.x);
        LAS float* rs = (LAS float*)(F.lds + RS_OFF);
        {
            const float* SSQ = (const float*)(F.ws + WS_SSQ);
            pg8::Unit uu;
            for (int i = 0; i < 2; ++i) if (S.next(i, uu)) {
                if (F.tid < 256) { const float* sp = SSQ + ((size_t)uu.pm * 256 + F.tid) * 32; float sa = 0.f, sl = 0.f;
#pragma unroll
                    for (int k = 0; k < 16; ++k) { sa += sp[k]; sl += sp[16 + k]; }
                    const float ra = 1.f / sqrtf(sa * (1.f / 1024.f) + EPS), rl = 1.f / sqrtf(sl * (1.f / 1024.f) + EPS);
                    rs[i * 512 + F.tid * 2] = ra / rl; rs[i * 512 + F.tid * 2 + 1] = rl; }
            }
        }
        __syncthreads();
        pg8::EpiOut E{args.in[0], args.in[1], F.out, (const PG8_LAS float*)rs};
        pg8::gemm_phase<pg8::EpiOut, pg8::StaticOrder, PG8_ALIGN, PG8_SP2>(F.lds + RING_OFF, g, S, E);
        if (BOTH(3)) GRID_BAR();
    }

    if (IN(4)) { final_norm(F, args); }
#undef IN
#undef BOTH
#undef GRID_BAR
}

extern "C" void kernel_launch(void* const* d_in, const int* in_sizes, int n_in, void* d_out, int out_size, void* d_ws, size_t ws_size, hipStream_t stream) {
    static int grid = 0;
    if (grid == 0) {
        if (n_in != 20 || ws_size < WS_END) { fprintf(stderr, "kernel_launch: unexpected n_in %d / ws %zu\n", n_in, ws_size); grid = -1; return; }
        int dev = 0, cus = 0, per_cu = 0;
        if (hipGetDevice(&dev) != hipSuccess || hipDeviceGetAttribute(&cus, hipDeviceAttributeMultiprocessorCount, dev) != hipSuccess) { grid = -1; return; }
        if (hipFuncSetAttribute((const void*)fwd_kernel, hipFuncAttributeMaxDynamicSharedMemorySize, LDS_BYTES) != hipSuccess) { fprintf(stderr, "kernel_launch: hipFuncSetAttribute failed\n"); grid = -1; return; }
        if (hipOccupancyMaxActiveBlocksPerMultiprocessor(&per_cu, (const void*)fwd_kernel, NWAVES * 64, LDS_BYTES) != hipSuccess || per_cu < 1)
            fprintf(stderr, "kernel_launch: note: occupancy query reports %d workgroups per CU\n", per_cu);
        (void)hipGetLastError();
        grid = cus;
    }
    if (grid < 0) return;
    if (N_LAUNCHES != PER_PHASE) { if (hipMemsetAsync((char*)d_ws + WS_CTL, 0, CTL_ZERO_BYTES, stream) != hipSuccess) return; }
    else { if (hipMemsetAsync((char*)d_ws + WS_CTL, 0, CTL_ZERO_BYTES, stream) != hipSuccess) return; }
    Args a{};
    for (int i = 0; i < 20; ++i) a.in[i] = (const float*)d_in[i];
    a.out = (float*)d_out; a.ws = (unsigned char*)d_ws;
    if (N_LAUNCHES == 1) {
        a.ph_lo = 0; a.ph_hi = PER_PHASE; a.li = 0;
        hipLaunchKernelGGL(fwd_kernel, dim3(grid), dim3(NWAVES * 64), LDS_BYTES, stream, a);
    } else {
        for (int li = 0; li < PER_PHASE; ++li) { a.ph_lo = li; a.ph_hi = li + 1; a.li = li;
            hipLaunchKernelGGL(fwd_kernel, dim3(grid), dim3(NWAVES * 64), LDS_BYTES, stream, a); }
    }
}
```

Baseline: 937.4 us.

## Rework attention masking, cache copy, sample decode, and split sample out-projection

```diff
diff --git a/kernel.hip b/kernel.hip
--- a/kernel.hip
+++ b/kernel.hip
@@ -381,8 +381,11 @@
 
 __device__ __forceinline__ void p0_transpose_item(const float* W, int K, int N, bf16* WT, LAS float* scr, int item, int lane) {
     const int nblk = N / 32, kb = item / nblk, nb = item % nblk, k0 = 64 * kb, n0 = 32 * nb;
-#pragma unroll 8
-    for (int i = 0; i < 32; ++i) { const int kk = 2 * i + (lane >> 5); scr[kk * 33 + (lane & 31)] = W[(size_t)(k0 + kk) * N + n0 + (lane & 31)]; }
+    f32x4 v[8];
+#pragma unroll
+    for (int i = 0; i < 8; ++i) v[i] = *(const f32x4*)(W + (size_t)(k0 + (lane >> 3) + 8 * i) * N + n0 + 4 * (lane & 7));
+#pragma unroll
+    for (int i = 0; i < 8; ++i) { LAS float* d = scr + ((lane >> 3) + 8 * i) * 33 + 4 * (lane & 7); d[0] = v[i][0]; d[1] = v[i][1]; d[2] = v[i][2]; d[3] = v[i][3]; }
     LDS_WAIT(); asm volatile("" ::: "memory");
     const int c = lane & 7;
 #pragma unroll
@@ -414,17 +417,22 @@
     }
     bf16* XN = (bf16*)(F.ws + WS_XN);
     const GAS f32x4* gin = (const GAS f32x4*)A.in[7] + F.lane;
-    for (int m = gw; m < MT; m += NGW) {
-        const float* xrow = (m < MP) ? A.in[0] + (size_t)m * DM : A.in[1] + (size_t)(m - MP) * DM;
-        const GAS f32x4* xr = (const GAS f32x4*)xrow + F.lane;
-        f32x4 v[4]; float s = 0.f;
-#pragma unroll
-        for (int j = 0; j < 4; ++j) { v[j] = xr[64 * j]; s += (v[j].x * v[j].x + v[j].y * v[j].y) + (v[j].z * v[j].z + v[j].w * v[j].w); }
-        const float rstd = 1.f / sqrtf(wave_sum(s) * (1.f / DM) + EPS);
-        GAS unsigned long long* o8 = (GAS unsigned long long*)(XN + (size_t)m * DM) + F.lane;
+    for (int m0 = gw; m0 < MT; m0 += 2 * NGW) {
+        const int m1 = (m0 + NGW < MT) ? m0 + NGW : m0;
+        const float* xr0 = (m0 < MP) ? A.in[0] + (size_t)m0 * DM : A.in[1] + (size_t)(m0 - MP) * DM;
+        const float* xr1 = (m1 < MP) ? A.in[0] + (size_t)m1 * DM : A.in[1] + (size_t)(m1 - MP) * DM;
+        f32x4 v[8]; float s0 = 0.f, s1 = 0.f;
+#pragma unroll
+        for (int j = 0; j < 4; ++j) { v[j] = ((const GAS f32x4*)xr0)[F.lane + 64 * j]; v[4 + j] = ((const GAS f32x4*)xr1)[F.lane + 64 * j]; }
+#pragma unroll
+        for (int j = 0; j < 4; ++j) { s0 += (v[j].x * v[j].x + v[j].y * v[j].y) + (v[j].z * v[j].z + v[j].w * v[j].w); s1 += (v[4 + j].x * v[4 + j].x + v[4 + j].y * v[4 + j].y) + (v[4 + j].z * v[4 + j].z + v[4 + j].w * v[4 + j].w); }
+        const float r0 = 1.f / sqrtf(wave_sum(s0) * (1.f / DM) + EPS), r1 = 1.f / sqrtf(wave_sum(s1) * (1.f / DM) + EPS);
+        GAS unsigned long long* o0 = (GAS unsigned long long*)(XN + (size_t)m0 * DM) + F.lane;
+        GAS unsigned long long* o1 = (GAS unsigned long long*)(XN + (size_t)m1 * DM) + F.lane;
 #pragma unroll
         for (int j = 0; j < 4; ++j) { const f32x4 g = gin[64 * j];
-            o8[64 * j] = (unsigned long long)pk2(v[j].x * rstd * g.x, v[j].y * rstd * g.y) | ((unsigned long long)pk2(v[j].z * rstd * g.z, v[j].w * rstd * g.w) << 32); }
+            o0[64 * j] = (unsigned long long)pk2(v[j].x * r0 * g.x, v[j].y * r0 * g.y) | ((unsigned long long)pk2(v[j].z * r0 * g.z, v[j].w * r0 * g.w) << 32);
+            o1[64 * j] = (unsigned long long)pk2(v[4 + j].x * r1 * g.x, v[4 + j].y * r1 * g.y) | ((unsigned long long)pk2(v[4 + j].z * r1 * g.z, v[4 + j].w * r1 * g.w) << 32); }
     }
     float* TAB = (float*)(F.ws + WS_TAB);
     const int gt = F.vcu * (NWAVES * 64) + F.tid, NGT = F.G * NWAVES * 64;
@@ -440,12 +448,16 @@
 }
 
 
+#ifndef BG_ON
+#define BG_ON 0
+#endif
 namespace att {
 constexpr int A_ACCO = 0;
 constexpr int A_ACCL = 32768;
 constexpr int A_BT = 33792;
-constexpr int A_WS = 35840;
-constexpr int A_KV = 40960;
+constexpr int A_NEG = A_BT + 3 * 1024;
+constexpr int A_WS = 37376;
+constexpr int A_KV = 41472;
 constexpr int A_END = A_KV + 8 * 8192;
 constexpr float THR = 8.0f;
 __device__ __forceinline__ int crow(int r, int hi) { return (r & 3) + 8 * (r >> 2) + 4 * hi; }
@@ -459,42 +471,42 @@
 
 struct WaveState { f32x16 o0, o1; float m, l; };
 
-constexpr unsigned SEG4 = 2040u * 256u, N4 = 64u * SEG4;
-struct BgCopy { unsigned cur, end; int pend0, pend1; f32x4 a0, a1, b0, b1; };
-__device__ __forceinline__ const f32x4* bg_src(const float* ck, const float* cv, unsigned ix) { const unsigned zb = ix / SEG4, off = ix - zb * SEG4; return (const f32x4*)(((zb >> 5) ? cv : ck) + ((size_t)(zb & 31u) * 2048 + 8) * 1024) + off; }
-__device__ __forceinline__ f32x4* bg_dst(float* out, unsigned ix) { const unsigned zb = ix / SEG4, off = ix - zb * SEG4; return (f32x4*)(out + ((zb >> 5) ? O_VS : O_KS) + (size_t)(zb & 31u) * 2048 * 1024) + off; }
-#define BG_STORE4(c, p, x0, x1) do { if ((p) < (c).end) __builtin_nontemporal_store(x0, bg_dst(out, (p))); if ((p) + 64u < (c).end) __builtin_nontemporal_store(x1, bg_dst(out, (p) + 64u)); } while (0)
-#define BG_LOAD4(c, p, x0, x1) do { if ((p) < (c).end) x0 = __builtin_nontemporal_load(bg_src(ck, cv, (p))); if ((p) + 64u < (c).end) x1 = __builtin_nontemporal_load(bg_src(ck, cv, (p) + 64u)); } while (0)
+constexpr unsigned GRP4 = 2048u, N4 = 64u * 96u * GRP4;
+struct BgCopy { unsigned cur, end; unsigned pend0, pend1; f32x4 a0, a1, b0, b1; f32x4* dump; };
+__device__ __forceinline__ const f32x4* bg_src(const float* ck, const float* cv, unsigned ix) { const unsigned g = ix / GRP4, off = ix - g * GRP4, zb = g / 96u, k = g - zb * 96u; return (const f32x4*)(((zb >> 5) ? cv : ck) + ((size_t)(zb & 31u) * 2048 + 16 * k + 8) * 1024) + off; }
+__device__ __forceinline__ f32x4* bg_dst(float* out, unsigned ix) { const unsigned g = ix / GRP4, off = ix - g * GRP4, zb = g / 96u, k = g - zb * 96u; return (f32x4*)(out + ((zb >> 5) ? O_VS : O_KS) + ((size_t)(zb & 31u) * 2048 + 16 * k) * 1024) + off; }
 template <int SET> __device__ __forceinline__ void bg_step(BgCopy& c, const float* ck, const float* cv, float* out, int lane) {
-    if (SET == 0) {
-        if (c.pend0) { const unsigned p = (unsigned)c.pend0 - 1u + (unsigned)lane; BG_STORE4(c, p, c.a0, c.a1); c.pend0 = 0; }
-        if (c.cur < c.end) { const unsigned p = c.cur + (unsigned)lane; BG_LOAD4(c, p, c.a0, c.a1); c.pend0 = (int)(c.cur + 1u); c.cur += 128u; }
-    } else {
-        if (c.pend1) { const unsigned p = (unsigned)c.pend1 - 1u + (unsigned)lane; BG_STORE4(c, p, c.b0, c.b1); c.pend1 = 0; }
-        if (c.cur < c.end) { const unsigned p = c.cur + (unsigned)lane; BG_LOAD4(c, p, c.b0, c.b1); c.pend1 = (int)(c.cur + 1u); c.cur += 128u; }
-    }
+    const unsigned pend = (unsigned)__builtin_amdgcn_readfirstlane((int)(SET == 0 ? c.pend0 : c.pend1));
+    const unsigned cur = (unsigned)__builtin_amdgcn_readfirstlane((int)c.cur), end = (unsigned)__builtin_amdgcn_readfirstlane((int)c.end);
+    f32x4* sp = (pend < end) ? bg_dst(out, pend) + lane : c.dump;
+    const unsigned ld = (cur < end) ? cur : (end >= 128u ? end - 128u : 0u);
+    const f32x4* lp = bg_src(ck, cv, ld) + lane;
+    if (SET == 0) { __builtin_nontemporal_store(c.a0, sp); __builtin_nontemporal_store(c.a1, sp + 64); c.a0 = __builtin_nontemporal_load(lp); c.a1 = __builtin_nontemporal_load(lp + 64); c.pend0 = (cur < end) ? cur : end; }
+    else          { __builtin_nontemporal_store(c.b0, sp); __builtin_nontemporal_store(c.b1, sp + 64); c.b0 = __builtin_nontemporal_load(lp); c.b1 = __builtin_nontemporal_load(lp + 64); c.pend1 = (cur < end) ? cur : end; }
+    c.cur = (cur < end) ? cur + 128u : end;
 }
 __device__ __forceinline__ void bg_flush(BgCopy& c, float* out, int lane) {
-    if (c.pend0) { const unsigned p = (unsigned)c.pend0 - 1u + (unsigned)lane; BG_STORE4(c, p, c.a0, c.a1); c.pend0 = 0; }
-    if (c.pend1) { const unsigned p = (unsigned)c.pend1 - 1u + (unsigned)lane; BG_STORE4(c, p, c.b0, c.b1); c.pend1 = 0; }
+    if (c.pend0 < c.end) { f32x4* sp = bg_dst(out, c.pend0) + lane; __builtin_nontemporal_store(c.a0, sp); __builtin_nontemporal_store(c.a1, sp + 64); c.pend0 = c.end; }
+    if (c.pend1 < c.end) { f32x4* sp = bg_dst(out, c.pend1) + lane; __builtin_nontemporal_store(c.b0, sp); __builtin_nontemporal_store(c.b1, sp + 64); c.pend1 = c.end; }
 }
 
 struct TileRegs { bf16x8 k[4]; v4u v[4]; };
-__device__ __forceinline__ void tile_issue(TileRegs& t, const bf16* Kh, const bf16* Vh, const Geo& g, int kp0, int lane) {
+struct TilePtrs { const char* k; const char* v[4]; };
+__device__ __forceinline__ void tile_ptrs(TilePtrs& tp, const bf16* Kh, const bf16* Vh, const Geo& g, int lane) {
     const int r32 = lane & 31, hi = lane >> 5;
-    { const bf16* kr = Kh + (size_t)tok_of(g, kp0, r32) * 1024 + 8 * hi;
-#pragma unroll
-      for (int ks = 0; ks < 4; ++ks) t.k[ks] = *(const bf16x8*)(kr + 16 * ks); }
-#pragma unroll
-    for (int i = 0; i < 4; ++i) {
-        const int row = 8 * i + (lane >> 3), cp = lane & 7;
-        const int cv = cp ^ (((row >> 1) & 1) << 2);
-        t.v[i] = *(const v4u*)(Vh + (size_t)tok_of(g, kp0, row) * 1024 + cv * 8);
-    }
+    tp.k = (const char*)(Kh + (size_t)tok_of(g, 0, r32) * 1024 + 8 * hi);
+#pragma unroll
+    for (int i = 0; i < 4; ++i) { const int row = 8 * i + (lane >> 3), cp = lane & 7; const int cv = cp ^ (((row >> 1) & 1) << 2); tp.v[i] = (const char*)(Vh + (size_t)tok_of(g, 0, row) * 1024 + cv * 8); }
+}
+__device__ __forceinline__ void tile_issue(TileRegs& t, const TilePtrs& tp, long boff) {
+#pragma unroll
+    for (int ks = 0; ks < 4; ++ks) t.k[ks] = *(const bf16x8*)(tp.k + boff + 32 * ks);
+#pragma unroll
+    for (int i = 0; i < 4; ++i) t.v[i] = *(const v4u*)(tp.v[i] + boff);
 }
 
 __device__ __forceinline__ void tile_compute(WaveState& st, const LAS unsigned char* Qw, const TileRegs& t, const Geo& g, int sbase,
-                                             LAS unsigned char* Vw, LAS float* wsf, const LAS float* bt, int lane) {
+                                             LAS unsigned char* Vw, LAS float* wsf, const LAS float* bt, const LAS float* neg, int lane) {
     const int r32 = lane & 31, hi = lane >> 5;
 #pragma unroll
     for (int i = 0; i < 4; ++i) *(LAS v4u*)(Vw + i * 1024 + lane * 16) = t.v[i];
@@ -504,15 +516,12 @@
     {
         const int sq = sbase + (r32 & g.im);
         const int qh = (r32 >> 4) & g.hb;
-#pragma unroll
-        for (int r = 0; r < 16; ++r) {
-            const int kk = crow(r, hi);
-            const int s = sq - (kk & g.im);
-            const bool valid = ((unsigned)s <= 128u) && ((((kk >> 4) & g.hb)) == qh);
-            const int sc = s < 0 ? 0 : (s > 128 ? 128 : s);
-            const float v = S[r] + bt[sc];
-            S[r] = valid ? v : -INFINITY;
-        }
+        const LAS float* bl = bt + (sq + 64 - 15 - 4 * hi);
+        const LAS float* b0 = (g.hb && qh != 0) ? neg : bl;
+        const LAS float* b1 = (g.hb && qh != 1) ? neg : bl - (g.hb ? 0 : 16);
+#pragma unroll
+        for (int r = 0; r < 16; ++r) { const int e0 = (r & 3) + 8 * ((r >> 2) & 1);
+            S[r] += (r < 8 ? b0 : b1)[15 - e0]; }
     }
     float mx = S[0];
 #pragma unroll
@@ -579,8 +588,9 @@
     const bf16* Kh = P + 1 * PREG + rowb * 1024 + h * 64;
     const bf16* Vh = P + 2 * PREG + rowb * 1024 + h * 64;
     { const float* TAB = (const float*)(F.ws + WS_TAB) + TAB_BT + h * 396; LAS float* bt = (LAS float*)(base + A_BT);
-      if (F.tid < 396) bt[F.tid] = TAB[F.tid]; }
+      for (int i = F.tid; i < 3 * 256 + 64; i += NWAVES * 64) { const int p = i >> 8, u = i & 255, sd = u - 64; bt[i] = (i < 768 && sd >= 0 && sd <= 128) ? TAB[p * 132 + sd] : -INFINITY; } }
     __syncthreads();
+    const LAS float* neg = (const LAS float*)(base + A_NEG);
     LAS unsigned char* Vw0 = base + A_KV + w * 8192;
     LAS unsigned char* Qw = Vw0 + 4096;
     const float* cck = A.in[2]; const float* ccv = A.in[3];
@@ -591,7 +601,7 @@
         if (pat == 0)      { g.dil = 16; g.im = 15; g.hb = 1; g.res = 2 * w;  qp0 = 16 * J;                 tl = 16 * (r32 & 15) + 2 * w + (r32 >> 4); }
         else if (pat == 1) { g.dil = 4;  g.im = 31; g.hb = 0; g.res = w & 3;  qp0 = 64 * J + 32 * (w >> 2); tl = 4 * (32 * (w >> 2) + r32) + (w & 3); }
         else               { g.dil = 1;  g.im = 31; g.hb = 0; g.res = 0;      qp0 = 256 * J + 32 * w;       tl = 32 * w + r32; }
-        const LAS float* bt = (const LAS float*)(base + A_BT) + (2 - pat) * 132;
+        const LAS float* bt = (const LAS float*)(base + A_BT) + (2 - pat) * 256;
         { const bf16* qrow = Qh + (size_t)tok_of(g, qp0, r32) * 1024 + 8 * hi;
 #pragma unroll
           for (int ks = 0; ks < 4; ++ks) { const bf16x8 qv = *(const bf16x8*)(qrow + 16 * ks); *(LAS bf16x8*)(Qw + ks * 1024 + lane * 16) = qv; } }
@@ -601,20 +611,26 @@
         int kp, kend, kstep, sb;
         if (pat == 0) { kp = 0; kend = 16 * J; kstep = 16; sb = 16 * J; }
         else { kp = qp0 - 128; kend = qp0; kstep = 32; sb = 128; if (kp < 0) { sb += kp; kp = 0; } }
-        TileRegs ta, tb;
-        tile_issue(ta, Kh, Vh, g, kp, lane);
+        TileRegs ta, tb; TilePtrs tp;
+        tile_ptrs(tp, Kh, Vh, g, lane);
+        const long tstr = (long)g.dil * 2048;
+        tile_issue(ta, tp, (long)kp * tstr);
 #pragma unroll 1
         for (;;) {
             bool more = (kp + kstep <= kend);
-            if (more) tile_issue(tb, Kh, Vh, g, kp + kstep, lane);
+            tile_issue(tb, tp, (long)(more ? kp + kstep : kp) * tstr);
+#if BG_ON
             bg_step<0>(bg, cck, ccv, F.out, lane);
-            tile_compute(st, Qw, ta, g, sb, Vw0, wsf, bt, lane);
+#endif
+            tile_compute(st, Qw, ta, g, sb, Vw0, wsf, bt, neg, lane);
             if (!more) break;
             kp += kstep; sb -= kstep;
             more = (kp + kstep <= kend);
-            if (more) tile_issue(ta, Kh, Vh, g, kp + kstep, lane);
+            tile_issue(ta, tp, (long)(more ? kp + kstep : kp) * tstr);
+#if BG_ON
             bg_step<1>(bg, cck, ccv, F.out, lane);
-            tile_compute(st, Qw, tb, g, sb, Vw0, wsf, bt, lane);
+#endif
+            tile_compute(st, Qw, tb, g, sb, Vw0, wsf, bt, neg, lane);
             if (!more) break;
             kp += kstep; sb -= kstep;
         }
@@ -698,11 +714,12 @@
                 for (int r = 0; r < TC; ++r) { const f32x2_t v = ab[r * 64 + lane]; hcar = v.x * hcar + v.y; hs[r * 64 + lane] = hcar; }
                 if (i == nchunk - 1) F.out[O_LP + (size_t)bidx0 * 1024 + ch0 + lane] = hcar;
             } else {
-                float hnext = A.in[5][(size_t)(i * 8) * 1024 + ch0 + lane];
-#pragma unroll 1
+                float hin[8];
+#pragma unroll
+                for (int sg = 0; sg < 8; ++sg) hin[sg] = A.in[5][(size_t)(i * 8 + sg) * 1024 + ch0 + lane];
+#pragma unroll
                 for (int sg = 0; sg < 8; ++sg) {
-                    hcar = hnext;
-                    if (sg < 7) hnext = A.in[5][(size_t)(i * 8 + sg + 1) * 1024 + ch0 + lane];
+                    hcar = hin[sg];
 #pragma unroll
                     for (int r8 = 0; r8 < 8; ++r8) { const int r = sg * 8 + r8; const f32x2_t v = ab[r * 64 + lane]; hcar = v.x * hcar + v.y; hs[r * 64 + lane] = hcar; }
                     F.out[O_LS + (size_t)(i * 8 + sg) * 1024 + ch0 + lane] = hcar;
@@ -747,7 +764,7 @@
                     const float xc = bf1(*(const LAS unsigned short*)(xs + row * 128 + ((((cl >> 3) ^ ((row >> 1) & 7))) << 4) + (cl & 7) * 2));
                     const float gx = sigmoidf_(ax[rg] + bgx[n]), ga = sigmoidf_(aa[rg] + bga[n]);
                     const float a = ex2(ga * la0[n]);
-                    const float mult = sqrtf(fmaxf(1.f - a * a, 0.f));
+                    const float mult = __builtin_amdgcn_sqrtf(fmaxf(1.f - a * a, 0.f));
                     ab[row * 64 + cl] = (f32x2_t){a, mult * gx * xc};
                 }
             }
@@ -819,19 +836,25 @@
     const float* ck = A.in[2]; const float* cv = A.in[3];
     const int lane = F.lane;
     att::bg_flush(bg, F.out, lane);
-    for (unsigned i0 = bg.cur + (unsigned)lane; i0 < bg.end; i0 += 512u) {
+    unsigned i0 = bg.cur;
+    for (; i0 + 512u <= bg.end; i0 += 512u) {
         f32x4 v[8];
 #pragma unroll
-        for (int u = 0; u < 8; ++u) { const unsigned ix = i0 + 64u * u; if (ix < bg.end) v[u] = __builtin_nontemporal_load(att::bg_src(ck, cv, ix)); }
-#pragma unroll
-        for (int u = 0; u < 8; ++u) { const unsigned ix = i0 + 64u * u; if (ix < bg.end) __builtin_nontemporal_store(v[u], att::bg_dst(F.out, ix)); }
-    }
+        for (int u = 0; u < 8; ++u) v[u] = __builtin_nontemporal_load(att::bg_src(ck, cv, i0 + (unsigned)lane + 64u * u));
+#pragma unroll
+        for (int u = 0; u < 8; ++u) __builtin_nontemporal_store(v[u], att::bg_dst(F.out, i0 + (unsigned)lane + 64u * u));
+    }
+    for (unsigned ix = i0 + (unsigned)lane; ix < bg.end; ix += 64u) { const f32x4 v = __builtin_nontemporal_load(att::bg_src(ck, cv, ix)); __builtin_nontemporal_store(v, att::bg_dst(F.out, ix)); }
     bg.cur = bg.end;
 }
 
 namespace smp {
+#ifndef SMP_STAMP
+#define SMP_STAMP(k) do {} while (0)
+#endif
 __device__ __forceinline__ void unit(Frame& F, const Args& A, int b, int g) {
-    const int t = F.wave, lane = F.lane;
+    int ln_ = F.lane; asm volatile("" : "+v"(ln_));
+    const int t = F.wave, lane = ln_;
     const int m = MP + b * 8 + t;
     const bf16* P = (const bf16*)(F.ws + WS_P);
     const float* TAB = (const float*)(F.ws + WS_TAB) + TAB_BT;
@@ -842,34 +865,46 @@
     float mr[4], l[4], o[4][4];
 #pragma unroll
     for (int i = 0; i < 4; ++i) { mr[i] = -INFINITY; l[i] = 0.f; o[i][0] = o[i][1] = o[i][2] = o[i][3] = 0.f; }
-    const int e0 = 49 * g, e1 = (e0 + 49 < 387) ? e0 + 49 : 387;
     const float* ck = A.in[2] + (size_t)b * 2048 * 1024; const float* cv = A.in[3] + (size_t)b * 2048 * 1024;
-    const float* nk = F.out + O_KS + (size_t)b * 2048 * 1024; const float* nv = F.out + O_VS + (size_t)b * 2048 * 1024;
-#define SMP_ROWPTR(e_, kr_, vr_) const int p_##kr_ = (e_) / 129, s_##kr_ = (e_) - 129 * p_##kr_; const int j_##kr_ = 2048 + t - (s_##kr_ << (2 * p_##kr_)); \
-        const float* kr_ = (j_##kr_ < 2048) ? ck + (size_t)j_##kr_ * 1024 : nk + (size_t)(j_##kr_ - 8) * 1024; \
-        const float* vr_ = (j_##kr_ < 2048) ? cv + (size_t)j_##kr_ * 1024 : nv + (size_t)(j_##kr_ - 8) * 1024;
-#define SMP_LOAD(K4, V4, e_) do { SMP_ROWPTR(e_, kr, vr) _Pragma("unroll") for (int i = 0; i < 4; ++i) { K4[i] = *(const f32x4*)(kr + 256 * i + 4 * lane); V4[i] = *(const f32x4*)(vr + 256 * i + 4 * lane); } } while (0)
-#define SMP_PROC(K4, V4, e_) do { const int p = (e_) / 129, s = (e_) - 129 * p; \
+    float* nk = F.out + O_KS + (size_t)b * 2048 * 1024; float* nv = F.out + O_VS + (size_t)b * 2048 * 1024;
+#define SMP_VISIT(v_) int j_, p_, s_, mult_; bool copy_; { const int vv = (v_); \
+        if (vv < 12) { const int k = 12 * g + vv; j_ = 16 * k + t; p_ = 2; s_ = 128 - k; mult_ = 1; copy_ = (j_ >= 8); } \
+        else if (vv < 24) { const int i2 = 12 * g + vv - 12; j_ = 1536 + t + 4 * i2; p_ = 1; s_ = 128 - i2; mult_ = ((i2 & 3) == 0) ? 2 : 1; copy_ = ((i2 & 1) == 0); } \
+        else { int n = 17 * g + vv - 24; const bool ok = (n <= 128); n = ok ? n : 128; j_ = 1920 + t + n; p_ = 0; s_ = 128 - n; mult_ = ok ? (1 + ((s_ & 3) == 0 ? 1 : 0) + ((s_ & 15) == 0 ? 1 : 0)) : 0; copy_ = ok && ((n & 7) == 0) && (j_ < 2048); } }
+#define SMP_LOAD(K4, V4, v_) do { SMP_VISIT(v_) (void)p_; (void)s_; (void)mult_; (void)copy_; \
+        const float* kr = (j_ < 2048) ? ck + (size_t)j_ * 1024 : nk + (size_t)(j_ - 8) * 1024; const float* vr = (j_ < 2048) ? cv + (size_t)j_ * 1024 : nv + (size_t)(j_ - 8) * 1024; \
+        _Pragma("unroll") for (int i = 0; i < 4; ++i) { K4[i] = *(const f32x4*)(kr + 256 * i + 4 * lane); V4[i] = *(const f32x4*)(vr + 256 * i + 4 * lane); } } while (0)
+#define SMP_PROC(K4, V4, v_) do { SMP_VISIT(v_) \
+        if (copy_) { f32x4* ko = (f32x4*)(nk + (size_t)(j_ - 8) * 1024) + lane; f32x4* vo = (f32x4*)(nv + (size_t)(j_ - 8) * 1024) + lane; \
+          _Pragma("unroll") for (int i = 0; i < 4; ++i) { __builtin_nontemporal_store(K4[i], ko + 64 * i); __builtin_nontemporal_store(V4[i], vo + 64 * i); } } \
+        if (mult_ > 0) { const float fm = (float)mult_; \
         _Pragma("unroll") for (int i = 0; i < 4; ++i) { \
             float d = K4[i][0] * q[i][0] + K4[i][1] * q[i][1] + K4[i][2] * q[i][2] + K4[i][3] * q[i][3]; \
             d += __shfl_xor(d, 1); d += __shfl_xor(d, 2); d += __shfl_xor(d, 4); d += __shfl_xor(d, 8); \
             const int hd = 4 * i + (lane >> 4); \
-            const float s2 = d + TAB[hd * 396 + p * 132 + s]; \
-            const float mn = fmaxf(mr[i], s2), al = ex2(mr[i] - mn), pp = ex2(s2 - mn); \
+            const float s2 = d + TAB[hd * 396 + p_ * 132 + s_]; \
+            const float mn = fmaxf(mr[i], s2), al = ex2(mr[i] - mn), pp = fm * ex2(s2 - mn); \
             l[i] = l[i] * al + pp; mr[i] = mn; \
-            _Pragma("unroll") for (int k = 0; k < 4; ++k) o[i][k] = o[i][k] * al + pp * V4[i][k]; } } while (0)
+            _Pragma("unroll") for (int k = 0; k < 4; ++k) o[i][k] = o[i][k] * al + pp * V4[i][k]; } } } while (0)
     {
-        f32x4 ka[4], va[4], kb[4], vb[4];
-        SMP_LOAD(ka, va, e0);
-#pragma unroll 1
-        for (int e = e0; e < e1; e += 2) {
-            if (e + 1 < e1) SMP_LOAD(kb, vb, e + 1);
-            SMP_PROC(ka, va, e);
-            if (e + 2 < e1) SMP_LOAD(ka, va, e + 2);
-            if (e + 1 < e1) SMP_PROC(kb, vb, e + 1);
-        }
-    }
-#undef SMP_ROWPTR
+        f32x4 k0[4], v0[4], k1[4], v1[4], k2[4], v2[4], k3[4], v3[4];
+#define SMP_RANGE(va, vb) do { const int ve_ = (vb); \
+        SMP_LOAD(k0, v0, (va)); SMP_LOAD(k1, v1, ((va) + 1 < ve_) ? (va) + 1 : ve_ - 1); SMP_LOAD(k2, v2, ((va) + 2 < ve_) ? (va) + 2 : ve_ - 1); \
+        _Pragma("unroll 1") for (int v = (va); v < ve_; v += 4) { \
+            SMP_LOAD(k3, v3, (v + 3 < ve_) ? v + 3 : ve_ - 1); SMP_PROC(k0, v0, v); \
+            SMP_LOAD(k0, v0, (v + 4 < ve_) ? v + 4 : ve_ - 1); if (v + 1 < ve_) SMP_PROC(k1, v1, v + 1); \
+            SMP_LOAD(k1, v1, (v + 5 < ve_) ? v + 5 : ve_ - 1); if (v + 2 < ve_) SMP_PROC(k2, v2, v + 2); \
+            SMP_LOAD(k2, v2, (v + 6 < ve_) ? v + 6 : ve_ - 1); if (v + 3 < ve_) SMP_PROC(k3, v3, v + 3); } } while (0)
+        SMP_STAMP(0);
+        SMP_RANGE(0, 12);
+        SMP_STAMP(1);
+        SMP_RANGE(12, 24);
+        SMP_STAMP(2);
+        SMP_RANGE(24, 41);
+        SMP_STAMP(3);
+#undef SMP_RANGE
+    }
+#undef SMP_VISIT
 #undef SMP_LOAD
 #undef SMP_PROC
     const size_t pi = ((size_t)(b * 8 + g) * 8 + t);
@@ -934,6 +969,52 @@
 #pragma unroll
         for (int j = 0; j < 4; ++j) { const f32x4 g = gf[64 * j]; zr[64 * j] = (f32x4){v[j].x * rstd * g.x, v[j].y * rstd * g.y, v[j].z * rstd * g.z, v[j].w * rstd * g.w}; }
     }
+}
+
+__device__ __forceinline__ void sample_outproj(Frame& F, const Args& A) {
+    int ln_ = F.lane; asm volatile("" : "+v"(ln_));
+    const int lane = ln_, r16 = lane & 15, g4 = lane >> 4, w = F.wave, half = w >> 2;
+    const bf16* Y = (const bf16*)(F.ws + WS_Y) + (size_t)MP * 2048; const bf16* W = (const bf16*)(F.ws + WS_WOUT);
+    const float* SSQ = (const float*)(F.ws + WS_SSQ) + (size_t)MP * 32;
+    LAS float* xch = (LAS float*)(F.lds + RING_OFF) + (w & 3) * 256;
+    for (int t0 = F.vcu * 4; t0 < 1024; t0 += F.G * 4) {
+        const int t = t0 + (w & 3), tr = t >> 6, tc = t & 63;
+        const bf16* ap = Y + (size_t)(16 * tr + r16) * 2048 + 8 * g4 + 1024 * half;
+        const bf16* bp = W + (size_t)(16 * tc + r16) * 2048 + 8 * g4 + 1024 * half;
+        f32x4 acc = {0.f, 0.f, 0.f, 0.f};
+#pragma unroll 1
+        for (int k0 = 0; k0 < 32; k0 += 8) {
+            bf16x8 af[8], bfm[8];
+#pragma unroll
+            for (int k = 0; k < 8; ++k) { af[k] = *(const bf16x8*)(ap + 32 * (k0 + k)); bfm[k] = *(const bf16x8*)(bp + 32 * (k0 + k)); }
+#pragma unroll
+            for (int k = 0; k < 8; ++k) acc = __builtin_amdgcn_mfma_f32_16x16x32_bf16(af[k], bfm[k], acc, 0, 0, 0);
+        }
+        float rsc;
+        { const f32x4* sp = (const f32x4*)(SSQ + (size_t)(16 * tr + r16) * 32 + 16 * half); float sa = 0.f;
+#pragma unroll
+          for (int k = 0; k < 4; ++k) { const f32x4 a = sp[k]; sa += (a[0] + a[1]) + (a[2] + a[3]); }
+          rsc = 1.f / sqrtf(sa * (1.f / 1024.f) + EPS); }
+        float v[4];
+#pragma unroll
+        for (int r = 0; r < 4; ++r) v[r] = __shfl(rsc, 4 * g4 + r) * acc[r];
+        if (half == 1) { *(LAS f32x4*)(xch + lane * 4) = (f32x4){v[0], v[1], v[2], v[3]}; }
+        __syncthreads();
+        if (half == 0) {
+            const f32x4 o = *(const LAS f32x4*)(xch + lane * 4);
+#pragma unroll
+            for (int r = 0; r < 4; ++r) { const size_t idx = (size_t)(16 * tr + 4 * g4 + r) * 1024 + 16 * tc + r16; F.out[O_YS + idx] = A.in[1][idx] + v[r] + o[r]; }
+        }
+        __syncthreads();
+    }
+}
+
+__device__ __forceinline__ void copy_range(Frame& F, att::BgCopy& bg) {
+    const unsigned per = (att::N4 + (unsigned)F.G - 1u) / (unsigned)F.G, lo = (unsigned)F.vcu * per, hi = (lo + per < att::N4) ? lo + per : att::N4;
+    const unsigned pw = (((hi - lo) + 7u) / 8u + 127u) & ~127u;
+    unsigned c0 = lo + (unsigned)F.wave * pw, c1 = c0 + pw; if (c0 > hi) c0 = hi; if (c1 > hi) c1 = hi;
+    bg.cur = c0; bg.end = c1; bg.pend0 = c1; bg.pend1 = c1; bg.dump = (f32x4*)(F.ws + 420 * MiB) + (size_t)blockIdx.x * 512 + F.tid;
+    bg.a0 = bg.a1 = bg.b0 = bg.b1 = (f32x4){0.f, 0.f, 0.f, 0.f};
 }
 
 __global__ void __launch_bounds__(NWAVES * 64, 2) fwd_kernel(Args args) {
@@ -975,11 +1056,7 @@
             if (u < 128) lru::lru_unit(F, args, u & 15, (u >> 4) * SEQ, SEQ, SEQ, false, u >> 4);
             else lru::lru_unit(F, args, u - 128, MP, MS, DECT, true, 0);
         }
-        att::BgCopy bg;
-        { const unsigned per = (att::N4 + (unsigned)F.G - 1u) / (unsigned)F.G, lo = (unsigned)F.vcu * per, hi = (lo + per < att::N4) ? lo + per : att::N4;
-          const unsigned pw = (((hi - lo) + 7u) / 8u + 127u) & ~127u;
-          unsigned c0 = lo + (unsigned)F.wave * pw, c1 = c0 + pw; if (c0 > hi) c0 = hi; if (c1 > hi) c1 = hi;
-          bg.cur = (P2_MASK & 8) ? c0 : c1; bg.end = c1; bg.pend0 = 0; bg.pend1 = 0; }
+        att::BgCopy bg; copy_range(F, bg);
         if (P2_MASK & 2) {
             const unsigned myq = xb_xcc_id() & 7u;
             for (unsigned qi = 0; qi < 8u; ++qi) {
@@ -1001,8 +1078,8 @@
     }
 
     if (IN(3)) {
-        pg8::Gemm g{(const pg8::bf16_t*)(F.ws + WS_Y), (const pg8::bf16_t*)(F.ws + WS_WOUT), MT, DM, DMIX};
-        pg8::StaticOrder S; S.init(MT, DM, F.G, (int)blockIdx.x);
+        pg8::Gemm g{(const pg8::bf16_t*)(F.ws + WS_Y), (const pg8::bf16_t*)(F.ws + WS_WOUT), MP, DM, DMIX};
+        pg8::StaticOrder S; S.init(MP, DM, F.G, (int)blockIdx.x);
         LAS float* rs = (LAS float*)(F.lds + RS_OFF);
         {
             const float* SSQ = (const float*)(F.ws + WS_SSQ);
@@ -1018,6 +1095,7 @@
         __syncthreads();
         pg8::EpiOut E{args.in[0], args.in[1], F.out, (const PG8_LAS float*)rs};
         pg8::gemm_phase<pg8::EpiOut, pg8::StaticOrder, PG8_ALIGN, PG8_SP2>(F.lds + RING_OFF, g, S, E);
+        sample_outproj(F, args);
         if (BOTH(3)) GRID_BAR();
     }
 
```

After: 843.5 us. 1.11x faster.
